# Kernel tuning notes

Measured on AMD Instinct MI355X. Metric: run time of the kernel, lower is better.

The kernel has to match this reference:

```python
"""One inference step (DEPTH = 2 layers) of a chunk-causal hybrid streaming encoder.

Each layer (same math for both request groups, shared parameter arrays):
  h = RMSNorm(x); p = h @ w_in  (one combined input projection, columns split into
      q | k | v of a sliding-window GQA head group and u|v of a chunked gMLP group)
  a = sliding-window (chunk-rounded band) GQA with learned per-head sinks + ALiBi
  m = gMLP spatial gating per 128-position chunk: u * (W_s v + b), W_s chunk-causal masked
  x = x + concat(RMSNorm(a), RMSNorm(m)) @ w_out
  x = x + ConvFFN(RMSNorm(x)):  (gelu(causal_dwconv3(h W_up)) * (h W_gate)) W_down
Final RMSNorm.

Inputs:
  x_prompt       (BATCH, SEQ, D_MODEL)              first SEQ frames of BATCH new streams
  x_sample       (DEC_BATCH, DEC_SEQ, D_MODEL)      next frames of DEC_BATCH running streams
  cache_swa_k    (DEPTH, DEC_BATCH, R, N_KV, HEAD_DIM), R = min(WINDOW, PAST_LEN)
  cache_swa_v    (DEPTH, DEC_BATCH, R, N_KV, HEAD_DIM)
  cache_ffn_conv (DEPTH, DEC_BATCH, CONV_W-1, D_FF)  last up-projected rows of the ConvFFN
Returns the tuple
  (y_prompt        (BATCH, SEQ, D_MODEL),
   y_sample        (DEC_BATCH, DEC_SEQ, D_MODEL),
   prompt_swa_k    (DEPTH, BATCH, WINDOW, N_KV, HEAD_DIM),
   prompt_swa_v    (DEPTH, BATCH, WINDOW, N_KV, HEAD_DIM),
   prompt_ffn_conv (DEPTH, BATCH, CONV_W-1, D_FF),
   sample_swa_k    (DEPTH, DEC_BATCH, R, N_KV, HEAD_DIM),
   sample_swa_v    (DEPTH, DEC_BATCH, R, N_KV, HEAD_DIM),
   sample_ffn_conv (DEPTH, DEC_BATCH, CONV_W-1, D_FF),
   sample_gmlp_v   (DEPTH, DEC_BATCH, DEC_SEQ, D_GMLP))
"""
import jax, jax.numpy as jnp
from jax import lax

D_MODEL = 1024
BATCH = 4
SEQ = 8192
DEPTH = 2
DEC_BATCH = 8
DEC_SEQ = 64
PAST_LEN = 4096

CHUNK = 64
WINDOW = 128
NB_PREV = WINDOW // CHUNK
BAND = (NB_PREV + 1) * CHUNK
HEAD_DIM = 64
D_ATTN = D_MODEL // 2
N_HEADS = D_ATTN // HEAD_DIM
N_KV = 2
REP = N_HEADS // N_KV
D_KV = N_KV * HEAD_DIM
D_GMLP = D_MODEL - D_ATTN
N_GROUPS = 8
GROUP_DIM = D_GMLP // N_GROUPS
TM_CHUNK = 128
D_MIX = D_ATTN + D_GMLP
D_IN = D_ATTN + 2 * D_KV + 2 * D_GMLP
D_FF = 2816
CONV_W = 3
EPS = 1e-6
NEG = -1e30


def _rmsnorm(x, g):
    x32 = x.astype(jnp.float32)
    y = x32 * lax.rsqrt(jnp.mean(x32 * x32, axis=-1, keepdims=True) + EPS)
    return y.astype(x.dtype) * g


def _alibi(nq, nk, offset):
    slopes = jnp.exp2(-8.0 * jnp.arange(1, N_HEADS + 1, dtype=jnp.float32) / N_HEADS)
    dist = jnp.abs(offset + jnp.arange(nq)[:, None] - jnp.arange(nk)[None, :]).astype(jnp.float32)
    return -slopes.reshape(N_KV, REP, 1, 1) * dist


def _sink_attend(q, k, v, bias, sinks):
    s = jnp.einsum('...qkrd,...skd->...krqs', q, k).astype(jnp.float32) * (HEAD_DIM ** -0.5) + bias
    sink = sinks.astype(jnp.float32).reshape(N_KV, REP, 1, 1)
    m = jnp.maximum(jnp.max(s, axis=-1, keepdims=True), sink)
    e = jnp.exp(s - m)
    p = e / (jnp.sum(e, axis=-1, keepdims=True) + jnp.exp(sink - m))
    return jnp.einsum('...krqs,...skd->...qkrd', p.astype(v.dtype), v)


def _swa_prompt(q, k, v, sinks):
    b, s = q.shape[:2]
    nc = s // CHUNK
    qb = q.reshape(b, nc, CHUNK, N_KV, REP, HEAD_DIM)

    def band(t):
        tp = jnp.pad(t, ((0, 0), (WINDOW, 0), (0, 0), (0, 0)))
        tp = tp.reshape(b, nc + NB_PREV, CHUNK, N_KV, HEAD_DIM)
        return jnp.concatenate([tp[:, j:j + nc] for j in range(NB_PREV + 1)], axis=2)

    key_pos = (jnp.arange(nc)[:, None] - NB_PREV) * CHUNK + jnp.arange(BAND)[None, :]
    mask = jnp.where(key_pos >= 0, 0.0, NEG).astype(jnp.float32)[:, None, None, None, :]
    bias = _alibi(CHUNK, BAND, WINDOW) + mask
    o = _sink_attend(qb, band(k), band(v), bias, sinks)
    return o.reshape(b, s, D_ATTN)


def _swa_sample(q, k, v, cache_k, cache_v, sinks):
    b, n = q.shape[:2]
    r = cache_k.shape[1]
    kk = jnp.concatenate([cache_k.astype(k.dtype), k], axis=1)
    vv = jnp.concatenate([cache_v.astype(v.dtype), v], axis=1)
    o = _sink_attend(q.reshape(b, n, N_KV, REP, HEAD_DIM), kk, vv, _alibi(n, r + n, r), sinks)
    return o.reshape(b, n, D_ATTN), kk[:, -r:], vv[:, -r:]


def _gmlp_pre(zp, v_g):
    z = jax.nn.gelu(zp)
    u, v = jnp.split(z, 2, axis=-1)
    lead = u.shape[:-1]
    v = _rmsnorm(v.reshape(*lead, N_GROUPS, GROUP_DIM), v_g.reshape(N_GROUPS, GROUP_DIM))
    return u.reshape(*lead, N_GROUPS, GROUP_DIM), v


def _tm_mask():
    i = jnp.arange(TM_CHUNK)
    return (i[None, :] // CHUNK) <= (i[:, None] // CHUNK)


def _gmlp_prompt(u, v, ws, bias):
    b, s = u.shape[:2]
    nc = s // TM_CHUNK
    ws_m = jnp.where(_tm_mask()[None], ws, 0.0)
    vb = v.reshape(b, nc, TM_CHUNK, N_GROUPS, GROUP_DIM)
    sp = jnp.einsum('gij,bcjgd->bcigd', ws_m, vb) + bias.T[:, :, None]
    return (u.reshape(b, nc, TM_CHUNK, N_GROUPS, GROUP_DIM) * sp).reshape(b, s, D_GMLP)


def _gmlp_sample(u, v, ws, bias):
    b, n = u.shape[:2]
    ws_m = jnp.where(_tm_mask()[:n, :n][None], ws[:, :n, :n], 0.0)
    sp = jnp.einsum('gij,bjgd->bigd', ws_m, v) + bias[:, :n].T[:, :, None]
    return (u * sp).reshape(b, n, D_GMLP), v.reshape(b, n, D_GMLP)


def _split_in(p):
    q, k, v, z = jnp.split(p, [D_ATTN, D_ATTN + D_KV, D_ATTN + 2 * D_KV], axis=-1)
    lead = q.shape[:-1]
    return q, k.reshape(*lead, N_KV, HEAD_DIM), v.reshape(*lead, N_KV, HEAD_DIM), z


def _mix_out(a, m, g_a, g_m, w_out):
    return jnp.concatenate([_rmsnorm(a, g_a), _rmsnorm(m, g_m)], axis=-1) @ w_out


def _conv_ffn(h, prev, w_up, w_gate, conv_w, conv_b, w_down):
    a = h @ w_up
    g = h @ w_gate
    ap = jnp.concatenate([prev.astype(a.dtype), a], axis=1)
    t = a.shape[1]
    c = conv_b
    for j in range(CONV_W):
        c = c + ap[:, j:j + t] * conv_w[j]
    y = (jax.nn.gelu(c) * g) @ w_down
    return y, ap[:, -(CONV_W - 1):]


def setup_inputs(seed: int = 0) -> dict:
    key = jax.random.key(seed)
    ks = jax.random.split(key, 24)
    f = jnp.float32
    r = min(WINDOW, PAST_LEN)
    nrm = lambda k, shape, s: jax.random.normal(k, shape, f) * s
    return {
        'x_prompt': nrm(ks[0], (BATCH, SEQ, D_MODEL), 1.0),
        'x_sample': nrm(ks[1], (DEC_BATCH, DEC_SEQ, D_MODEL), 1.0),
        'cache_swa_k': nrm(ks[2], (DEPTH, DEC_BATCH, r, N_KV, HEAD_DIM), 1.0),
        'cache_swa_v': nrm(ks[3], (DEPTH, DEC_BATCH, r, N_KV, HEAD_DIM), 1.0),
        'cache_ffn_conv': nrm(ks[4], (DEPTH, DEC_BATCH, CONV_W - 1, D_FF), 1.0),
        'norm1_g': 1.0 + nrm(ks[5], (DEPTH, D_MODEL), 0.02),
        'w_in': nrm(ks[6], (DEPTH, D_MODEL, D_IN), D_MODEL ** -0.5),
        'attn_sinks': nrm(ks[7], (DEPTH, N_HEADS), 0.5),
        'gmlp_v_g': 1.0 + nrm(ks[8], (DEPTH, D_GMLP), 0.02),
        'gmlp_ws': nrm(ks[9], (DEPTH, N_GROUPS, TM_CHUNK, TM_CHUNK), TM_CHUNK ** -0.5),
        'gmlp_b': 1.0 + nrm(ks[10], (DEPTH, N_GROUPS, TM_CHUNK), 0.1),
        'attn_out_g': 1.0 + nrm(ks[11], (DEPTH, D_ATTN), 0.02),
        'gmlp_out_g': 1.0 + nrm(ks[12], (DEPTH, D_GMLP), 0.02),
        'w_out': nrm(ks[13], (DEPTH, D_MIX, D_MODEL), D_MIX ** -0.5),
        'norm2_g': 1.0 + nrm(ks[14], (DEPTH, D_MODEL), 0.02),
        'w_up': nrm(ks[15], (DEPTH, D_MODEL, D_FF), D_MODEL ** -0.5),
        'w_gate': nrm(ks[16], (DEPTH, D_MODEL, D_FF), D_MODEL ** -0.5),
        'conv_w': nrm(ks[17], (DEPTH, CONV_W, D_FF), CONV_W ** -0.5),
        'conv_b': nrm(ks[18], (DEPTH, D_FF), 0.01),
        'w_down': nrm(ks[19], (DEPTH, D_FF, D_MODEL), D_FF ** -0.5),
        'final_g': 1.0 + nrm(ks[20], (D_MODEL,), 0.02),
    }


def reference(x_prompt, x_sample, cache_swa_k, cache_swa_v, cache_ffn_conv, norm1_g, w_in,
              attn_sinks, gmlp_v_g, gmlp_ws, gmlp_b, attn_out_g, gmlp_out_g, w_out, norm2_g,
              w_up, w_gate, conv_w, conv_b, w_down, final_g):
    xp, xs = x_prompt, x_sample
    bp = xp.shape[0]
    pk, pv, pc, sk, sv, sc, sg = [], [], [], [], [], [], []
    for l in range(DEPTH):
        q, k, v, z = _split_in(_rmsnorm(xp, norm1_g[l]) @ w_in[l])
        a = _swa_prompt(q, k, v, attn_sinks[l])
        u, gv = _gmlp_pre(z, gmlp_v_g[l])
        m = _gmlp_prompt(u, gv, gmlp_ws[l], gmlp_b[l])
        xp = xp + _mix_out(a, m, attn_out_g[l], gmlp_out_g[l], w_out[l])
        y, c_st = _conv_ffn(_rmsnorm(xp, norm2_g[l]), jnp.zeros((bp, CONV_W - 1, D_FF), xp.dtype),
                            w_up[l], w_gate[l], conv_w[l], conv_b[l], w_down[l])
        xp = xp + y
        pk.append(k[:, -WINDOW:])
        pv.append(v[:, -WINDOW:])
        pc.append(c_st)
        q, k, v, z = _split_in(_rmsnorm(xs, norm1_g[l]) @ w_in[l])
        a, nk, nv = _swa_sample(q, k, v, cache_swa_k[l], cache_swa_v[l], attn_sinks[l])
        u, gv = _gmlp_pre(z, gmlp_v_g[l])
        m, g_st = _gmlp_sample(u, gv, gmlp_ws[l], gmlp_b[l])
        xs = xs + _mix_out(a, m, attn_out_g[l], gmlp_out_g[l], w_out[l])
        y, c_st = _conv_ffn(_rmsnorm(xs, norm2_g[l]), cache_ffn_conv[l],
                            w_up[l], w_gate[l], conv_w[l], conv_b[l], w_down[l])
        xs = xs + y
        sk.append(nk)
        sv.append(nv)
        sc.append(c_st)
        sg.append(g_st)
    y_prompt = _rmsnorm(xp, final_g)
    y_sample = _rmsnorm(xs, final_g)
    return (y_prompt, y_sample, jnp.stack(pk), jnp.stack(pv), jnp.stack(pc),
            jnp.stack(sk), jnp.stack(sv), jnp.stack(sc), jnp.stack(sg))
```

## Files before the change

kernel.hip:

```cpp
#include <hip/hip_runtime.h>
#include <hip/hip_cooperative_groups.h>
#include <cstdio>
#include <cstdint>
namespace cg = cooperative_groups;
#define MK_MULTI 0
namespace pg8 {
#define PG8_LAS __attribute__((address_space(3)))
typedef unsigned short bf16_t;
typedef short bf16x8 __attribute__((ext_vector_type(8)));
typedef float f32x4 __attribute__((ext_vector_type(4)));
typedef unsigned u32x4 __attribute__((ext_vector_type(4)));
constexpr int BM = 256, BK = 64, HALF = 128, HTB = HALF * BK * 2  , STAGE_BYTES = 8 * HTB, NXCD = 8, WGM = 8;

__host__ __device__ __forceinline__ int lds_byte(int r, int c) { const int st = (r >> 4) * 2 + (c >> 5), rr = r & 15, cc = c & 31, ob = rr * 64 + cc * 2; return st * 1024 + (ob ^ (((ob >> 9) & 1) << 5)); }
__host__ __device__ __forceinline__ void stage_rc(int b, int& R, int& C) { const int st = b / 1024, sb = b % 1024, swz = sb ^ (((sb >> 9) & 1) << 5); R = (st >> 1) * 16 + swz / 64; C = (st & 1) * 32 + (swz % 64) / 2; }
__host__ __device__ __forceinline__ int perm32(int rho) { const int n = rho >> 4, i = rho & 15; return 8 * (i >> 2) + 4 * n + (i & 3); }

struct Unit { int pm, pn; };
struct Gemm { const bf16_t* A; const bf16_t* Bt; int M, N, K; };

struct StaticOrder {
    int nM, nN, nwg, G, c;
    __host__ __device__ void init(int M, int N, int G_, int c_) { nM = M / BM; nN = N / BM; nwg = nM * nN; G = G_; c = c_; }
    __host__ __device__ bool next(int i, Unit& u) const {
        const long L = (long)i * G + c; if (L >= nwg) return false;
        int wgid = (int)L; { const int q = nwg / NXCD, r = nwg % NXCD, xcd = wgid % NXCD, off = wgid / NXCD; wgid = (xcd < r ? xcd * (q + 1) : r * (q + 1) + (xcd - r) * q) + off; }
        const int nig = WGM * nN, gid = wgid / nig, fm = gid * WGM, gsz = (nM - fm) < WGM ? (nM - fm) : WGM;
        u.pm = fm + ((wgid % nig) % gsz); u.pn = (wgid % nig) / gsz; return true;
    }
    __device__ __forceinline__ void a_ready(const Unit&) const {}
    __device__ __forceinline__ void done(const Unit&) const {}
};

__device__ __forceinline__ unsigned cvt_pk_bf16(float lo, float hi) { unsigned r; asm volatile("v_cvt_pk_bf16_f32 %0, %1, %2" : "=v"(r) : "v"(lo), "v"(hi)); return r; }
typedef float f32x2 __attribute__((ext_vector_type(2)));
constexpr int MP = 32768, MS = 512, MT = MP + MS, DMODEL = 1024, DIN = 1792, DFF = 2816, SEQ = 8192, DSEQ = 64;
__device__ __forceinline__ float gelu_t(float x) {
    const float u = x * (1.0f + 0.044715f * x * x);
    const float e = __builtin_amdgcn_exp2f(u * (-2.0f * 0.7978845608f * 1.4426950409f));
    return x * __builtin_amdgcn_rcpf(1.0f + e);
}
__device__ __forceinline__ u32x4 pack8(f32x4 v0, f32x4 v1) { u32x4 w; w.x = cvt_pk_bf16(v0[0], v0[1]); w.y = cvt_pk_bf16(v0[2], v0[3]); w.z = cvt_pk_bf16(v1[0], v1[1]); w.w = cvt_pk_bf16(v1[2], v1[3]); return w; }
__device__ __forceinline__ f32x4 gelu4(f32x4 v) { return (f32x4){gelu_t(v[0]), gelu_t(v[1]), gelu_t(v[2]), gelu_t(v[3])}; }

struct EpiIn {
    static constexpr bool PERM = true, AFTER_DRAIN = false;
    bf16_t *Q, *Kb, *Vb, *U, *GV; float *pk, *pv, *sk, *sv;
    __device__ __forceinline__ void operator()(const f32x4 (&acc)[2][2][4][2], const Unit& u, int wr, int wc, int fr, int fq) const {
        const int row0 = u.pm * BM + wr * 64 + fr, pn = u.pn;
        const int cw = wc * 32 + 8 * fq;
#pragma unroll
        for (int ai = 0; ai < 2; ++ai)
#pragma unroll
            for (int m = 0; m < 4; ++m) {
                const int row = row0 + ai * HALF + m * 16;
#pragma unroll
                for (int bj = 0; bj < 2; ++bj) {
                    f32x4 v0 = acc[ai][bj][m][0], v1 = acc[ai][bj][m][1];
                    if (pn < 2) {
                        *(u32x4*)(Q + (size_t)row * 512 + pn * 256 + bj * HALF + cw) = pack8(v0, v1);
                    } else if (pn == 2) {
                        bf16_t* dst = bj == 0 ? Kb : Vb;
                        *(u32x4*)(dst + (size_t)row * 128 + cw) = pack8(v0, v1);
                        float* o = nullptr;
                        if (row < MP) { const int t = row & (SEQ - 1), b = row >> 13; if (t >= SEQ - 128) o = (bj == 0 ? pk : pv) + ((size_t)(b * 128 + (t - (SEQ - 128))) * 128 + cw); }
                        else { const int rs = row - MP, b = rs >> 6, i = rs & 63; o = (bj == 0 ? sk : sv) + ((size_t)(b * 128 + 64 + i) * 128 + cw); }
                        if (o) { *(f32x4*)o = v0; *(f32x4*)(o + 4) = v1; }
                    } else if (pn < 5) {
                        *(u32x4*)(U + (size_t)row * 512 + (pn - 3) * 256 + bj * HALF + cw) = pack8(gelu4(v0), gelu4(v1));
                    } else {
                        *(u32x4*)(GV + (size_t)row * 512 + (pn - 5) * 256 + bj * HALF + cw) = pack8(gelu4(v0), gelu4(v1));
                    }
                }
                asm volatile("" ::: "memory");
            }
    }
};
struct EpiRes {
    static constexpr bool PERM = false, AFTER_DRAIN = false;
    const float* bp; const float* bs; float* X;
    __device__ __forceinline__ void operator()(const f32x4 (&acc)[2][2][4][2], const Unit& u, int wr, int wc, int fr, int fq) const {
        const int row0 = u.pm * BM + wr * 64 + fr; const int col0 = u.pn * BM + wc * 32 + 4 * fq;
        const float* base = (u.pm * BM < MP) ? bp : bs - (size_t)MP * DMODEL;
#pragma unroll
        for (int ai = 0; ai < 2; ++ai)
#pragma unroll
            for (int m = 0; m < 4; ++m) {
                const size_t off = (size_t)(row0 + ai * HALF + m * 16) * DMODEL + col0;
#pragma unroll
                for (int bj = 0; bj < 2; ++bj)
#pragma unroll
                    for (int n = 0; n < 2; ++n) { const f32x4 b = *(const f32x4*)(base + off + bj * HALF + n * 16); *(f32x4*)(X + off + bj * HALF + n * 16) = b + acc[ai][bj][m][n]; }
                asm volatile("" ::: "memory");
            }
    }
};
struct EpiUG {
    static constexpr bool PERM = true, AFTER_DRAIN = false;
    bf16_t *AU, *GG; float *pc, *sc;
    __device__ __forceinline__ void operator()(const f32x4 (&acc)[2][2][4][2], const Unit& u, int wr, int wc, int fr, int fq) const {
        const int row0 = u.pm * BM + wr * 64 + fr; const bool up = u.pn < 11;
        bf16_t* dst = up ? AU : GG; const int colt = (up ? u.pn : u.pn - 11) * BM + wc * 32 + 8 * fq;
#pragma unroll
        for (int ai = 0; ai < 2; ++ai)
#pragma unroll
            for (int m = 0; m < 4; ++m) {
                const int row = row0 + ai * HALF + m * 16;
                float* o = nullptr;
                if (up) {
                    if (row < MP) { const int t = row & (SEQ - 1); if (t >= SEQ - 2) o = pc + (size_t)((row >> 13) * 2 + (t - (SEQ - 2))) * DFF; }
                    else { const int rs = row - MP, i = rs & 63; if (i >= 62) o = sc + (size_t)((rs >> 6) * 2 + (i - 62)) * DFF; }
                }
#pragma unroll
                for (int bj = 0; bj < 2; ++bj) {
                    const f32x4 v0 = acc[ai][bj][m][0], v1 = acc[ai][bj][m][1];
                    *(u32x4*)(dst + (size_t)row * DFF + colt + bj * HALF) = pack8(v0, v1);
                    if (o) { *(f32x4*)(o + colt + bj * HALF) = v0; *(f32x4*)(o + colt + bj * HALF + 4) = v1; }
                }
                asm volatile("" ::: "memory");
            }
    }
};
template <class Epi, class Sched, bool ALIGN_EPI = false, bool SP2 = false>
__device__ __forceinline__ void gemm_phase(PG8_LAS unsigned char* lds, const Gemm g, const Sched& S, const Epi& E) {
    int tid_ = threadIdx.x; asm volatile("" : "+v"(tid_));
    const int tid = tid_, wid = __builtin_amdgcn_readfirstlane(tid >> 6), lane = tid & 63, wr = wid >> 2, wc = wid & 3, fr = lane & 15, fq = lane >> 4;
    const int K = g.K, nt = K / BK;
    unsigned voffA[2], voffB[2];
#pragma unroll
    for (int i = 0; i < 2; ++i) { int R, C; stage_rc(tid * 16 + i * 8192, R, C); const int Rb = Epi::PERM ? ((R & ~31) + perm32(R & 31)) : R;
        voffA[i] = (unsigned)(R * K + C) * 2u; voffB[i] = (unsigned)(Rb * K + C) * 2u; }
    const size_t kstep = (size_t)(BK * 2);
    const size_t hstep = (size_t)HALF * K * 2;
    const size_t tstep = 2 * hstep;
    const unsigned ldsw = (unsigned)wid * 1024u;
    const int aoff = lds_byte(wr * 64 + fr, fq * 8), boff = lds_byte(wc * 32 + fr, fq * 8);
#define PG8_SA(b, h) (((b) * 2 + (h)) * HTB)
#define PG8_SB(b, h) ((4 + (b) * 2 + (h)) * HTB)
#define PG8_STAGE(bufoff, gbase, voff) do { _Pragma("unroll") for (int _i = 0; _i < 2; ++_i) \
        __builtin_amdgcn_global_load_lds((const unsigned*)((const char*)(gbase) + (voff)[_i]), (PG8_LAS unsigned*)(lds + (bufoff) + ldsw + _i * 8192), 16, 0, 0); } while (0)
#define PG8_LDA(dst, b, h) do { _Pragma("unroll") for (int m = 0; m < 4; ++m) _Pragma("unroll") for (int k = 0; k < 2; ++k) dst[m][k] = *(const PG8_LAS bf16x8*)(lds + PG8_SA(b, h) + aoff + m * 2048 + k * 1024); } while (0)
#define PG8_LDB(dst, b, h) do { _Pragma("unroll") for (int n = 0; n < 2; ++n) _Pragma("unroll") for (int k = 0; k < 2; ++k) dst[n][k] = *(const PG8_LAS bf16x8*)(lds + PG8_SB(b, h) + boff + n * 2048 + k * 1024); } while (0)
#define PG8_MMA(ai, bj, At, Bt) do { __builtin_amdgcn_s_setprio(1); _Pragma("unroll") for (int m = 0; m < 4; ++m) _Pragma("unroll") for (int n = 0; n < 2; ++n) _Pragma("unroll") for (int k = 0; k < 2; ++k) \
        acc[ai][bj][m][n] = __builtin_amdgcn_mfma_f32_16x16x32_bf16(Bt[n][k], At[m][k], acc[ai][bj][m][n], 0, 0, 0); __builtin_amdgcn_s_setprio(0); } while (0)
#define PG8_WAIT_V(n) asm volatile("s_waitcnt vmcnt(" #n ")" ::: "memory")
#define PG8_WAIT_L(n) asm volatile("s_waitcnt lgkmcnt(" #n ")" ::: "memory")
#define PG8_BAR __builtin_amdgcn_s_barrier()
#define PG8_SCHED __builtin_amdgcn_sched_barrier(0)
    Unit cur, nxt; int ui = 0;
    if (!S.next(0, cur)) return;
    f32x4 acc[2][2][4][2];
#pragma unroll
    for (int a = 0; a < 2; ++a)
#pragma unroll
        for (int b = 0; b < 2; ++b)
#pragma unroll
            for (int m = 0; m < 4; ++m)
#pragma unroll
                for (int n = 0; n < 2; ++n) acc[a][b][m][n] = (f32x4){0.f, 0.f, 0.f, 0.f};
    bf16x8 At[4][2], B0[2][2], B1[2][2];
    const char* cA = (const char*)g.A + (size_t)cur.pm * tstep; const char* cB = (const char*)g.Bt + (size_t)cur.pn * tstep;
    S.a_ready(cur);
    if constexpr (SP2) {
        PG8_STAGE(PG8_SB(0, 0), cB, voffB); PG8_STAGE(PG8_SB(0, 1), cB + hstep, voffB); PG8_STAGE(PG8_SA(0, 0), cA, voffA); PG8_STAGE(PG8_SA(0, 1), cA + hstep, voffA);
        if (wr == 1) PG8_BAR;
        PG8_WAIT_V(2); PG8_BAR;
        PG8_STAGE(PG8_SB(1, 0), cB + kstep, voffB); PG8_STAGE(PG8_SA(1, 0), cA + kstep, voffA); PG8_STAGE(PG8_SB(1, 1), cB + hstep + kstep, voffB);
        PG8_WAIT_V(6); PG8_BAR;
    } else {
        PG8_STAGE(PG8_SB(0, 0), cB, voffB); PG8_STAGE(PG8_SA(0, 0), cA, voffA); PG8_STAGE(PG8_SB(0, 1), cB + hstep, voffB); PG8_STAGE(PG8_SA(0, 1), cA + hstep, voffA);
        if (wr == 1) PG8_BAR;
        PG8_WAIT_V(4); PG8_BAR;
        PG8_STAGE(PG8_SB(1, 0), cB + kstep, voffB); PG8_STAGE(PG8_SA(1, 0), cA + kstep, voffA); PG8_STAGE(PG8_SB(1, 1), cB + hstep + kstep, voffB);
        PG8_WAIT_V(6); PG8_BAR;
    }
    for (;;) {
        const bool has_next = S.next(ui + 1, nxt);
        const char* nA = has_next ? (const char*)g.A + (size_t)nxt.pm * tstep : cA; const char* nB = has_next ? (const char*)g.Bt + (size_t)nxt.pn * tstep : cB;
        for (int t = 0; t < nt; t += 2) {
            const bool last = (t == nt - 2);
            const char* a1 = cA + (size_t)(t + 1) * kstep;
            const char* a2 = last ? nA : cA + (size_t)(t + 2) * kstep; const char* b2 = last ? nB : cB + (size_t)(t + 2) * kstep;
            const char* a3 = a2 + kstep; const char* b3 = b2 + kstep;
            if (last && has_next) S.a_ready(nxt);
            if constexpr (SP2) {
            PG8_LDB(B0, 0, 0); PG8_LDB(B1, 0, 1); PG8_SCHED; PG8_LDA(At, 0, 0); PG8_STAGE(PG8_SA(1, 1), a1 + hstep, voffA);
            PG8_WAIT_V(8); PG8_WAIT_L(0); PG8_BAR; PG8_MMA(0, 0, At, B0); PG8_MMA(0, 1, At, B1); PG8_BAR; PG8_SCHED;
            PG8_LDA(At, 0, 1); PG8_STAGE(PG8_SB(0, 0), b2, voffB); PG8_STAGE(PG8_SB(0, 1), b2 + hstep, voffB); PG8_STAGE(PG8_SA(0, 0), a2, voffA);
            PG8_WAIT_V(8); PG8_WAIT_L(0); PG8_BAR; PG8_MMA(1, 0, At, B0); PG8_MMA(1, 1, At, B1); PG8_BAR; PG8_SCHED;
            PG8_LDB(B0, 1, 0); PG8_LDB(B1, 1, 1); PG8_SCHED; PG8_LDA(At, 1, 0); PG8_STAGE(PG8_SA(0, 1), a2 + hstep, voffA);
            PG8_WAIT_V(8); PG8_WAIT_L(0); PG8_BAR; PG8_MMA(0, 0, At, B0); PG8_MMA(0, 1, At, B1); PG8_BAR; PG8_SCHED;
            PG8_LDA(At, 1, 1); PG8_STAGE(PG8_SB(1, 0), b3, voffB); PG8_STAGE(PG8_SB(1, 1), b3 + hstep, voffB); PG8_STAGE(PG8_SA(1, 0), a3, voffA);
            PG8_WAIT_V(8); PG8_WAIT_L(0); PG8_BAR; PG8_MMA(1, 0, At, B0); PG8_MMA(1, 1, At, B1); PG8_BAR; PG8_SCHED;
            } else {
            PG8_LDB(B0, 0, 0); PG8_SCHED; PG8_LDA(At, 0, 0); PG8_STAGE(PG8_SA(1, 1), a1 + hstep, voffA);
            PG8_WAIT_L(8); PG8_BAR; PG8_WAIT_L(0); PG8_MMA(0, 0, At, B0); PG8_BAR; PG8_SCHED;
            PG8_LDB(B1, 0, 1); PG8_STAGE(PG8_SB(0, 0), b2, voffB);
            PG8_BAR; PG8_WAIT_L(0); PG8_MMA(0, 1, At, B1); PG8_BAR;
            PG8_LDA(At, 0, 1); PG8_STAGE(PG8_SA(0, 0), a2, voffA);
            PG8_BAR; PG8_WAIT_L(0); PG8_MMA(1, 0, At, B0); PG8_BAR; PG8_SCHED;
            PG8_STAGE(PG8_SB(0, 1), b2 + hstep, voffB);
            PG8_WAIT_V(6); PG8_BAR; PG8_MMA(1, 1, At, B1); PG8_BAR;
            PG8_LDB(B0, 1, 0); PG8_SCHED; PG8_LDA(At, 1, 0); PG8_STAGE(PG8_SA(0, 1), a2 + hstep, voffA);
            PG8_WAIT_L(8); PG8_BAR; PG8_WAIT_L(0); PG8_MMA(0, 0, At, B0); PG8_BAR; PG8_SCHED;
            PG8_LDB(B1, 1, 1); PG8_STAGE(PG8_SB(1, 0), b3, voffB);
            PG8_BAR; PG8_WAIT_L(0); PG8_MMA(0, 1, At, B1); PG8_BAR;
            PG8_LDA(At, 1, 1); PG8_STAGE(PG8_SA(1, 0), a3, voffA);
            PG8_BAR; PG8_WAIT_L(0); PG8_MMA(1, 0, At, B0); PG8_BAR; PG8_SCHED;
            PG8_STAGE(PG8_SB(1, 1), b3 + hstep, voffB);
            PG8_WAIT_V(6); PG8_BAR; PG8_MMA(1, 1, At, B1); PG8_BAR;
            }
        }
        if constexpr (ALIGN_EPI) { if (wr == 0) PG8_BAR; }
        if constexpr (!Epi::AFTER_DRAIN) { E(acc, cur, wr, wc, fr, fq); S.done(cur); }
        if (!has_next) break;
#pragma unroll
        for (int a = 0; a < 2; ++a)
#pragma unroll
            for (int b = 0; b < 2; ++b)
#pragma unroll
                for (int m = 0; m < 4; ++m)
#pragma unroll
                    for (int n = 0; n < 2; ++n) acc[a][b][m][n] = (f32x4){0.f, 0.f, 0.f, 0.f};
        cur = nxt; cA = nA; cB = nB; ++ui;
        if constexpr (ALIGN_EPI) { if (wr == 1) PG8_BAR; }
    }
    PG8_WAIT_V(0);
    if constexpr (!ALIGN_EPI) { if (wr == 0) PG8_BAR; }
    PG8_BAR;
    if constexpr (Epi::AFTER_DRAIN) { E.fused(acc, cur, wr, wc, fr, fq, lds, wid, lane); S.done(cur); }
#undef PG8_SA
#undef PG8_SB
#undef PG8_STAGE
#undef PG8_LDA
#undef PG8_LDB
#undef PG8_MMA
#undef PG8_WAIT_V
#undef PG8_WAIT_L
#undef PG8_BAR
#undef PG8_SCHED
}
}
#define LAS __attribute__((address_space(3)))
using pg8::bf16_t; using pg8::bf16x8; using pg8::f32x4; using pg8::u32x4; using pg8::cvt_pk_bf16;
using pg8::MP; using pg8::MS; using pg8::MT; using pg8::DMODEL; using pg8::DIN; using pg8::DFF; using pg8::SEQ;
typedef float f32x16 __attribute__((ext_vector_type(16)));
typedef unsigned u32x2 __attribute__((ext_vector_type(2)));
constexpr int NWAVES = 8, NTHR = 512;
constexpr int LDS_BYTES = 147456;
constexpr float EPS = 1e-6f, LOG2E = 1.4426950408889634f;
constexpr size_t MiB = 1u << 20;
constexpr size_t WS_WIN = 1 * MiB, WS_WOUT = 8 * MiB, WS_WUG = 12 * MiB, WS_WDN = 34 * MiB, WS_WSB = 45 * MiB, WS_H = 46 * MiB, WS_R2 = 111 * MiB;
constexpr size_t SZ_Q = (size_t)MT * 512 * 2, SZ_KV = (size_t)MT * 128 * 2, SZ_AM = (size_t)MT * 1024 * 2, SZ_FF = (size_t)MT * DFF * 2;
constexpr size_t WS_Q = WS_R2, WS_K = WS_Q + SZ_Q, WS_V = WS_K + SZ_KV, WS_U = WS_V + SZ_KV, WS_GV = WS_U + SZ_Q, WS_AM = WS_GV + SZ_Q;
constexpr size_t WS_AU = WS_R2, WS_GG = WS_AU + SZ_FF, WS_END = WS_GG + SZ_FF;
static_assert(WS_AM + SZ_AM <= WS_END && WS_END <= 512 * MiB, "ws map");
constexpr size_t O_YP = 0, O_YS = 33554432, O_PK = 34078720, O_PV = 34209792, O_PC = 34340864, O_SK = 34385920, O_SV = 34648064, O_SC = 34910208, O_SG = 35000320;

struct Params { const float* in[21]; float* out; unsigned char* ws; int ph_lo, ph_hi; };
enum { I_XP = 0, I_XS, I_CK, I_CV, I_CC, I_N1G, I_WIN, I_SINK, I_VG, I_WS, I_GB, I_AOG, I_GOG, I_WOUT, I_N2G, I_WUP, I_WGATE, I_CW, I_CB, I_WDN, I_FG };

__device__ __forceinline__ float wave_sum(float v) {
#pragma unroll
    for (int o = 1; o < 64; o <<= 1) v += __shfl_xor(v, o);
    return v;
}
__device__ __forceinline__ float bf2f(unsigned short b) { return __uint_as_float((unsigned)b << 16); }
__device__ __forceinline__ int crow(int r, int hi) { return (r & 3) + 8 * (r >> 2) + 4 * hi; }
#define LDS_WAIT() asm volatile("s_waitcnt lgkmcnt(0)" ::: "memory")
constexpr int CW_BAR = 4096;
constexpr int LDS_BARST = LDS_BYTES - 64;
#define XB_TMO      128
#define XB_XCNT(j)  (256  + 64 * (j))
#define XB_XSUB(j)  (1280 + 64 * (j))
#define XB_XGEN(j)  (2304 + 64 * (j))
#define XB_TOP      3328
#define XB_TOPGEN   3392
#define XCD_BAR_WORDS 3456
#define XB_SPIN_CAP (1u << 18)

__device__ __forceinline__ unsigned xb_ld(unsigned* p)              { return __hip_atomic_load(p, __ATOMIC_RELAXED, __HIP_MEMORY_SCOPE_AGENT); }
__device__ __forceinline__ unsigned xb_add(unsigned* p, unsigned v) { return __hip_atomic_fetch_add(p, v, __ATOMIC_RELAXED, __HIP_MEMORY_SCOPE_AGENT); }
__device__ __forceinline__ unsigned xb_xcc_id() { return (unsigned)__builtin_amdgcn_s_getreg((3 << 11) | 20) & 0xFu; }
#define XB_SPIN(cond, bar) do { unsigned _sp = 0; while (cond) { __builtin_amdgcn_s_sleep(1); \
    if ((++_sp & 255u) == 0u) { if (xb_ld(&(bar)[XB_TMO])) break; if (_sp > XB_SPIN_CAP) { atomicAdd(&(bar)[XB_TMO], 1u); break; } } } } while (0)

struct XcdBarrier {
    unsigned* bar; unsigned x;
    volatile LAS unsigned* st;
};

__device__ __forceinline__ XcdBarrier xcd_barrier_post(unsigned* bar, volatile LAS unsigned* st) {
    XcdBarrier b; b.bar = bar; b.x = xb_xcc_id(); b.st = st;
    if (threadIdx.x == 0) (void)xb_add(&bar[XB_XCNT(b.x)], 1u);
    return b;
}
__device__ __forceinline__ void xcd_barrier_complete(unsigned* bar, unsigned x, unsigned& nloc, unsigned& nx) {
    const unsigned G = gridDim.x * gridDim.y * gridDim.z;
    unsigned sum, cnt, mine, sp = 0u;
    for (;;) {
        sum = 0u; cnt = 0u; mine = 0u;
#pragma unroll
        for (unsigned j = 0; j < 16; ++j) { const unsigned c = xb_ld(&bar[XB_XCNT(j)]); sum += c; cnt += (c > 0u) ? 1u : 0u; mine = (j == x) ? c : mine; }
        if (sum == G) break;
        __builtin_amdgcn_s_sleep(1);
        if ((++sp & 255u) == 0u) { if (xb_ld(&bar[XB_TMO])) break; if (sp > XB_SPIN_CAP) { atomicAdd(&bar[XB_TMO], 1u); break; } }
    }
    nloc = mine > 0u ? mine : 1u; nx = cnt > 0u ? cnt : 1u;
}

__device__ __forceinline__ void xcd_barrier(const XcdBarrier& b) {
    asm volatile("s_waitcnt vmcnt(0)" ::: "memory");
    __syncthreads();
    if (threadIdx.x == 0) {
        unsigned* bar = b.bar;
        __builtin_amdgcn_s_waitcnt(0);
        unsigned nloc = b.st[0], nx = b.st[1];
        if (nloc == 0u) { xcd_barrier_complete(bar, b.x, nloc, nx); b.st[0] = nloc; b.st[1] = nx; }
        const unsigned old = xb_add(&bar[XB_XSUB(b.x)], 1u);
        const unsigned gen = old / nloc;
        if (old + 1u == (gen + 1u) * nloc) {
            __builtin_amdgcn_fence(__ATOMIC_RELEASE, "agent");
            asm volatile("s_waitcnt vmcnt(0)" ::: "memory");
            const unsigned og = xb_add(&bar[XB_TOP], 1u);
            const unsigned tg = og / nx;
            if (og + 1u == (tg + 1u) * nx) xb_add(&bar[XB_TOPGEN], 1u);
            else XB_SPIN(xb_ld(&bar[XB_TOPGEN]) == tg, bar);
            __builtin_amdgcn_fence(__ATOMIC_ACQUIRE, "agent");
            xb_add(&bar[XB_XGEN(b.x)], 1u);
            asm volatile("s_waitcnt vmcnt(0)" ::: "memory");
        } else {
            XB_SPIN(xb_ld(&bar[XB_XGEN(b.x)]) == gen, bar);
            __builtin_amdgcn_fence(__ATOMIC_ACQUIRE, "agent");
            asm volatile("s_waitcnt vmcnt(0)" ::: "memory");
        }
    }
    __syncthreads();
}


__device__ __forceinline__ void p0_transpose_item(const float* W, int K, int N, bf16_t* WT, int row_off, LAS float* scr, int item, int lane) {
    const int nblk = N / 32, kb = item / nblk, nb = item % nblk, k0 = 64 * kb, n0 = 32 * nb;
#pragma unroll 8
    for (int i = 0; i < 32; ++i) { const int kk = 2 * i + (lane >> 5); scr[kk * 33 + (lane & 31)] = W[(size_t)(k0 + kk) * N + n0 + (lane & 31)]; }
    LDS_WAIT();
    const int c = lane & 7;
#pragma unroll
    for (int j = 0; j < 4; ++j) { const int n = (lane >> 3) + 8 * j; const LAS float* s = scr + (8 * c) * 33 + n;
        u32x4 o; o.x = cvt_pk_bf16(s[0 * 33], s[1 * 33]); o.y = cvt_pk_bf16(s[2 * 33], s[3 * 33]); o.z = cvt_pk_bf16(s[4 * 33], s[5 * 33]); o.w = cvt_pk_bf16(s[6 * 33], s[7 * 33]);
        *(u32x4*)(WT + (size_t)(row_off + n0 + n) * K + k0 + 8 * c) = o; }
    LDS_WAIT();
}
__device__ __forceinline__ void p0_prologue(const Params& P, LAS unsigned char* lds, int G) {
    int tid_ = threadIdx.x; asm volatile("" : "+v"(tid_)); const int tid = tid_, lane = tid & 63, wave = tid >> 6;
    LAS float* scr = (LAS float*)(lds + wave * 16384);
    const int gw = blockIdx.x * NWAVES + wave, NGW = G * NWAVES;
    constexpr int I_IN = 16 * (DIN / 32), I_OUT = 16 * 32, I_UP = 16 * (DFF / 32), I_DN = (DFF / 64) * 32, I_L = I_IN + I_OUT + 2 * I_UP + I_DN;
    for (int it = gw; it < 2 * I_L; it += NGW) {
        const int l = it / I_L; int r = it % I_L;
        bf16_t* win = (bf16_t*)(P.ws + WS_WIN) + (size_t)l * DIN * 1024; bf16_t* wout = (bf16_t*)(P.ws + WS_WOUT) + (size_t)l * 1024 * 1024;
        bf16_t* wug = (bf16_t*)(P.ws + WS_WUG) + (size_t)l * 2 * DFF * 1024; bf16_t* wdn = (bf16_t*)(P.ws + WS_WDN) + (size_t)l * 1024 * DFF;
        if (r < I_IN) { p0_transpose_item(P.in[I_WIN] + (size_t)l * 1024 * DIN, 1024, DIN, win, 0, scr, r, lane); continue; } r -= I_IN;
        if (r < I_OUT) { p0_transpose_item(P.in[I_WOUT] + (size_t)l * 1024 * 1024, 1024, 1024, wout, 0, scr, r, lane); continue; } r -= I_OUT;
        if (r < I_UP) { p0_transpose_item(P.in[I_WUP] + (size_t)l * 1024 * DFF, 1024, DFF, wug, 0, scr, r, lane); continue; } r -= I_UP;
        if (r < I_UP) { p0_transpose_item(P.in[I_WGATE] + (size_t)l * 1024 * DFF, 1024, DFF, wug, DFF, scr, r, lane); continue; } r -= I_UP;
        p0_transpose_item(P.in[I_WDN] + (size_t)l * DFF * 1024, DFF, 1024, wdn, 0, scr, r, lane);
    }
    const int gt = blockIdx.x * NTHR + tid, NGT = G * NTHR;
    bf16_t* wsb = (bf16_t*)(P.ws + WS_WSB);
    for (int i = gt; i < 2 * 8 * 128 * 128 / 4; i += NGT) { const f32x4 v = *(const f32x4*)(P.in[I_WS] + (size_t)i * 4); u32x2 o; o.x = cvt_pk_bf16(v[0], v[1]); o.y = cvt_pk_bf16(v[2], v[3]); *(u32x2*)(wsb + (size_t)i * 4) = o; }
    for (int i = gt; i < 2 * 8 * 64 * 128 / 4; i += NGT) { const int e = i * 4, c = e & 127, r = (e >> 7) & 63, lb = e >> 13; const size_t src = ((size_t)lb * 128 + 64 + r) * 128 + c, dst = ((size_t)lb * 128 + r) * 128 + c;
        *(f32x4*)(P.out + O_SK + dst) = *(const f32x4*)(P.in[I_CK] + src); *(f32x4*)(P.out + O_SV + dst) = *(const f32x4*)(P.in[I_CV] + src); }
}
template <bool TO_BF16> __device__ __forceinline__ void norm_rows(const float* xp, const float* xs, const float* g, bf16_t* H, float* O, int G) {
    int tid_ = threadIdx.x; asm volatile("" : "+v"(tid_)); const int tid = tid_, lane = tid & 63, wave = tid >> 6; const int gw = blockIdx.x * NWAVES + wave, NGW = G * NWAVES;
    f32x4 gv[4];
#pragma unroll
    for (int j = 0; j < 4; ++j) gv[j] = *(const f32x4*)(g + 4 * lane + 256 * j);
    for (int m = gw; m < MT; m += NGW) {
        const float* xr = (m < MP) ? xp + (size_t)m * DMODEL : xs + (size_t)(m - MP) * DMODEL;
        f32x4 v[4]; float s = 0.f;
#pragma unroll
        for (int j = 0; j < 4; ++j) { v[j] = *(const f32x4*)(xr + 4 * lane + 256 * j); s += (v[j][0] * v[j][0] + v[j][1] * v[j][1]) + (v[j][2] * v[j][2] + v[j][3] * v[j][3]); }
        const float rstd = __builtin_amdgcn_rsqf(wave_sum(s) * (1.f / DMODEL) + EPS);
#pragma unroll
        for (int j = 0; j < 4; ++j) { const f32x4 y = v[j] * rstd * gv[j];
            if (TO_BF16) { u32x2 o; o.x = cvt_pk_bf16(y[0], y[1]); o.y = cvt_pk_bf16(y[2], y[3]); *(u32x2*)(H + (size_t)m * DMODEL + 4 * lane + 256 * j) = o; }
            else *(f32x4*)(O + (size_t)m * DMODEL + 4 * lane + 256 * j) = y; }
    }
}
__device__ __forceinline__ void store_t(bf16_t* AM, size_t row, int col0, int hi, const f32x16 (&o)[2], float rstd, const float* gain) {
#pragma unroll
    for (int db = 0; db < 2; ++db)
#pragma unroll
        for (int rq = 0; rq < 4; ++rq) { const int c = col0 + 32 * db + 8 * rq + 4 * hi; const f32x4 gg = *(const f32x4*)(gain + c);
            u32x2 w; w.x = cvt_pk_bf16(o[db][4 * rq] * rstd * gg[0], o[db][4 * rq + 1] * rstd * gg[1]); w.y = cvt_pk_bf16(o[db][4 * rq + 2] * rstd * gg[2], o[db][4 * rq + 3] * rstd * gg[3]);
            *(u32x2*)(AM + row * 1024 + c) = w; }
}
constexpr int KS_STRIDE = 144, VT_STRIDE = 400;
constexpr int AT_KS = 0, AT_VT = 2 * 192 * KS_STRIDE, AT_SS = AT_VT + 2 * 64 * VT_STRIDE;
__device__ __forceinline__ void attn_item(const Params& P, LAS unsigned char* lds, int l, bool smp, int b, int c) {
    int tid_ = threadIdx.x; asm volatile("" : "+v"(tid_)); const int tid = tid_, lane = tid & 63, h = __builtin_amdgcn_readfirstlane(tid >> 6), r32 = lane & 31, hi = lane >> 5;
    const bf16_t* Q = (const bf16_t*)(P.ws + WS_Q); const bf16_t* Kb = (const bf16_t*)(P.ws + WS_K); const bf16_t* Vb = (const bf16_t*)(P.ws + WS_V); bf16_t* AM = (bf16_t*)(P.ws + WS_AM);
    const size_t rowbase = smp ? (size_t)MP + b * 64 : (size_t)b * SEQ + c * 64;
#pragma unroll 2
    for (int it = 0; it < 6; ++it) {
        const int idx = tid + it * NTHR, key = idx >> 4, ch = idx & 15, kvh = ch >> 3, d0 = (ch & 7) * 8;
        u32x4 kk = (u32x4){0u, 0u, 0u, 0u}, vv = kk;
        if (smp && key < 128) {
            const size_t src = (((size_t)(l * 8 + b) * 128 + key) * 2 + kvh) * 64 + d0;
            const f32x4 a0 = *(const f32x4*)(P.in[I_CK] + src), a1 = *(const f32x4*)(P.in[I_CK] + src + 4), b0 = *(const f32x4*)(P.in[I_CV] + src), b1 = *(const f32x4*)(P.in[I_CV] + src + 4);
            kk = pg8::pack8(a0, a1); vv = pg8::pack8(b0, b1);
        } else {
            long row = -1;
            if (smp) row = (long)MP + b * 64 + (key - 128); else { const int tok = (c - 2) * 64 + key; if (tok >= 0) row = (long)b * SEQ + tok; }
            if (row >= 0) { kk = *(const u32x4*)(Kb + row * 128 + ch * 8); vv = *(const u32x4*)(Vb + row * 128 + ch * 8); }
        }
        *(LAS u32x4*)(lds + AT_KS + (kvh * 192 + key) * KS_STRIDE + d0 * 2) = kk;
        LAS unsigned short* vt = (LAS unsigned short*)(lds + AT_VT + (kvh * 64 + d0) * VT_STRIDE + key * 2);
#pragma unroll
        for (int e = 0; e < 4; ++e) { const unsigned w = vv[e]; vt[(2 * e) * (VT_STRIDE / 2)] = (unsigned short)(w & 0xffffu); vt[(2 * e + 1) * (VT_STRIDE / 2)] = (unsigned short)(w >> 16); }
    }
    __syncthreads();
    const int kvh = h >> 2;
    const float slope = __builtin_amdgcn_exp2f(-(float)(h + 1)), sink = P.in[I_SINK][l * 8 + h];
    const float* ga = P.in[I_AOG] + l * 512;
#pragma unroll 1
    for (int qb = 0; qb < 2; ++qb) {
        bf16x8 qf[4];
        const bf16_t* qp = Q + (rowbase + 32 * qb + r32) * 512 + h * 64 + hi * 8;
#pragma unroll
        for (int ds = 0; ds < 4; ++ds) qf[ds] = *(const bf16x8*)(qp + ds * 16);
        f32x16 s[6];
#pragma unroll
        for (int kb = 0; kb < 6; ++kb) {
            s[kb] = (f32x16){};
#pragma unroll
            for (int ds = 0; ds < 4; ++ds) { const bf16x8 kf = *(const LAS bf16x8*)(lds + AT_KS + (kvh * 192 + 32 * kb + r32) * KS_STRIDE + (ds * 16 + hi * 8) * 2);
                s[kb] = __builtin_amdgcn_mfma_f32_32x32x16_bf16(kf, qf[ds], s[kb], 0, 0, 0); }
            asm volatile("" ::: "memory");
        }
        const int iq = 32 * qb + r32; const int jmin = smp ? 0 : (2 - c) * 64;
        float mx = -3.0e38f;
#pragma unroll
        for (int kb = 0; kb < 6; ++kb)
#pragma unroll
            for (int r = 0; r < 16; ++r) { const int j = 32 * kb + crow(r, hi); const int dd = 128 + iq - j; const float dist = (float)(dd < 0 ? -dd : dd);
                float v = s[kb][r] * 0.125f - slope * dist; if (j < jmin) v = -1.0e30f; s[kb][r] = v; mx = fmaxf(mx, v); }
        mx = fmaxf(mx, __shfl_xor(mx, 32)); mx = fmaxf(mx, sink);
        float sum = 0.f;
#pragma unroll
        for (int kb = 0; kb < 6; ++kb)
#pragma unroll
            for (int r = 0; r < 16; ++r) { const float e = __builtin_amdgcn_exp2f((s[kb][r] - mx) * LOG2E); s[kb][r] = e; sum += e; }
        sum += __shfl_xor(sum, 32);
        const float inv = 1.0f / (sum + __builtin_amdgcn_exp2f((sink - mx) * LOG2E));
        f32x16 oacc[2]; oacc[0] = (f32x16){}; oacc[1] = (f32x16){};
#pragma unroll
        for (int kb = 0; kb < 6; ++kb)
#pragma unroll
            for (int sl = 0; sl < 2; ++sl) {
                u32x4 pw; pw.x = cvt_pk_bf16(s[kb][8 * sl + 0], s[kb][8 * sl + 1]); pw.y = cvt_pk_bf16(s[kb][8 * sl + 2], s[kb][8 * sl + 3]); pw.z = cvt_pk_bf16(s[kb][8 * sl + 4], s[kb][8 * sl + 5]); pw.w = cvt_pk_bf16(s[kb][8 * sl + 6], s[kb][8 * sl + 7]);
                const bf16x8 pf = __builtin_bit_cast(bf16x8, pw);
#pragma unroll
                for (int db = 0; db < 2; ++db) {
                    const LAS unsigned char* vp = lds + AT_VT + (kvh * 64 + 32 * db + r32) * VT_STRIDE + (32 * kb + 16 * sl + 4 * hi) * 2;
                    const u32x2 lo = *(const LAS u32x2*)vp, hh = *(const LAS u32x2*)(vp + 16);
                    const bf16x8 vf = __builtin_bit_cast(bf16x8, (u32x4){lo.x, lo.y, hh.x, hh.y});
                    oacc[db] = __builtin_amdgcn_mfma_f32_32x32x16_bf16(vf, pf, oacc[db], 0, 0, 0);
                }
                asm volatile("" ::: "memory");
            }
        float ss = 0.f;
#pragma unroll
        for (int db = 0; db < 2; ++db) { oacc[db] = oacc[db] * inv;
#pragma unroll
            for (int r = 0; r < 16; ++r) ss += oacc[db][r] * oacc[db][r]; }
        ss += __shfl_xor(ss, 32);
        LAS float* SS = (LAS float*)(lds + AT_SS) + qb * 256;
        if (hi == 0) SS[r32 * 8 + h] = ss;
        __syncthreads();
        const LAS f32x4* sp = (const LAS f32x4*)SS + r32 * 2; const f32x4 a = sp[0], bq = sp[1];
        const float tot = (a[0] + a[1]) + (a[2] + a[3]) + (bq[0] + bq[1]) + (bq[2] + bq[3]);
        store_t(AM, rowbase + 32 * qb + r32, h * 64, hi, oacc, __builtin_amdgcn_rsqf(tot * (1.f / 512.f) + EPS), ga);
    }
    __syncthreads();
}
constexpr int GM_VSTRIDE = 272, GM_WAVE = 64 * GM_VSTRIDE, GM_SS = 8 * GM_WAVE;
static_assert(GM_SS + 4096 <= LDS_BYTES && AT_SS + 2048 <= LDS_BYTES, "lds");
__device__ __forceinline__ void gmlp_item(const Params& P, LAS unsigned char* lds, int l, bool smp, int b, int c) {
    int tid_ = threadIdx.x; asm volatile("" : "+v"(tid_)); const int tid = tid_, lane = tid & 63, g = __builtin_amdgcn_readfirstlane(tid >> 6), r32 = lane & 31, hi = lane >> 5;
    const bf16_t* U = (const bf16_t*)(P.ws + WS_U); const bf16_t* GV = (const bf16_t*)(P.ws + WS_GV); bf16_t* AM = (bf16_t*)(P.ws + WS_AM);
    const bf16_t* Wg = (const bf16_t*)(P.ws + WS_WSB) + (size_t)(l * 8 + g) * 128 * 128;
    const size_t rowbase = smp ? (size_t)MP + b * 64 : (size_t)b * SEQ + c * 128;
    const int n = smp ? 64 : 128, nib = n >> 5;
    LAS unsigned char* vt = lds + g * GM_WAVE;
    {
        const int ch = lane & 7; const float* vg = P.in[I_VG] + l * 512 + g * 64 + ch * 8; const f32x4 g0 = *(const f32x4*)vg, g1 = *(const f32x4*)(vg + 4);
        for (int it = 0; it < n / 8; ++it) {
            const int j = it * 8 + (lane >> 3);
            const u32x4 raw = *(const u32x4*)(GV + (rowbase + j) * 512 + g * 64 + ch * 8);
            float x[8];
#pragma unroll
            for (int e = 0; e < 4; ++e) { x[2 * e] = __uint_as_float(raw[e] << 16); x[2 * e + 1] = __uint_as_float(raw[e] & 0xffff0000u); }
            float ss = 0.f;
#pragma unroll
            for (int e = 0; e < 8; ++e) ss += x[e] * x[e];
            ss += __shfl_xor(ss, 1); ss += __shfl_xor(ss, 2); ss += __shfl_xor(ss, 4);
            const float rstd = __builtin_amdgcn_rsqf(ss * (1.f / 64.f) + EPS);
#pragma unroll
            for (int e = 0; e < 4; ++e) { x[e] = x[e] * rstd * g0[e]; x[4 + e] = x[4 + e] * rstd * g1[e]; }
            if (smp) { float* o = P.out + O_SG + ((size_t)(l * 8 + b) * 64 + j) * 512 + g * 64 + ch * 8; *(f32x4*)o = (f32x4){x[0], x[1], x[2], x[3]}; *(f32x4*)(o + 4) = (f32x4){x[4], x[5], x[6], x[7]}; }
            LAS unsigned short* w = (LAS unsigned short*)(vt + (ch * 8) * GM_VSTRIDE + j * 2);
#pragma unroll
            for (int e = 0; e < 4; ++e) { const unsigned pk = cvt_pk_bf16(x[2 * e], x[2 * e + 1]); w[(2 * e) * (GM_VSTRIDE / 2)] = (unsigned short)(pk & 0xffffu); w[(2 * e + 1) * (GM_VSTRIDE / 2)] = (unsigned short)(pk >> 16); }
        }
        LDS_WAIT();
    }
    const float* gb = P.in[I_GB] + (size_t)(l * 8 + g) * 128;
    const float* gm = P.in[I_GOG] + l * 512;
#pragma unroll 1
    for (int ib = 0; ib < nib; ++ib) {
        f32x16 macc[2]; macc[0] = (f32x16){}; macc[1] = (f32x16){};
        const int i = 32 * ib + r32; const int nk = ib < 2 ? 4 : 8;
        const bf16_t* wp = Wg + (size_t)i * 128 + hi * 8;
#pragma unroll 4
        for (int ks = 0; ks < nk; ++ks) {
            const bf16x8 wf = *(const bf16x8*)(wp + ks * 16);
            const bf16x8 v0 = *(const LAS bf16x8*)(vt + r32 * GM_VSTRIDE + (16 * ks + 8 * hi) * 2), v1 = *(const LAS bf16x8*)(vt + (32 + r32) * GM_VSTRIDE + (16 * ks + 8 * hi) * 2);
            macc[0] = __builtin_amdgcn_mfma_f32_32x32x16_bf16(v0, wf, macc[0], 0, 0, 0); macc[1] = __builtin_amdgcn_mfma_f32_32x32x16_bf16(v1, wf, macc[1], 0, 0, 0);
        }
        const float bias = gb[i]; const bf16_t* up = U + (rowbase + i) * 512 + g * 64 + 4 * hi;
        float ss = 0.f;
#pragma unroll
        for (int db = 0; db < 2; ++db)
#pragma unroll
            for (int rq = 0; rq < 4; ++rq) { const u32x2 uu = *(const u32x2*)(up + 32 * db + 8 * rq);
                const float u0 = __uint_as_float(uu.x << 16), u1 = __uint_as_float(uu.x & 0xffff0000u), u2 = __uint_as_float(uu.y << 16), u3 = __uint_as_float(uu.y & 0xffff0000u);
                f32x16& a = macc[db];
                a[4 * rq] = (a[4 * rq] + bias) * u0; a[4 * rq + 1] = (a[4 * rq + 1] + bias) * u1; a[4 * rq + 2] = (a[4 * rq + 2] + bias) * u2; a[4 * rq + 3] = (a[4 * rq + 3] + bias) * u3;
                ss += (a[4 * rq] * a[4 * rq] + a[4 * rq + 1] * a[4 * rq + 1]) + (a[4 * rq + 2] * a[4 * rq + 2] + a[4 * rq + 3] * a[4 * rq + 3]); }
        ss += __shfl_xor(ss, 32);
        LAS float* SS = (LAS float*)(lds + GM_SS) + (ib & 1) * 256;
        if (hi == 0) SS[r32 * 8 + g] = ss;
        __syncthreads();
        const LAS f32x4* sp = (const LAS f32x4*)SS + r32 * 2; const f32x4 a = sp[0], bq = sp[1];
        const float tot = (a[0] + a[1]) + (a[2] + a[3]) + (bq[0] + bq[1]) + (bq[2] + bq[3]);
        store_t(AM + 512, rowbase + i, g * 64, hi, macc, __builtin_amdgcn_rsqf(tot * (1.f / 512.f) + EPS), gm);
    }
    __syncthreads();
}
__device__ __forceinline__ void conv_phase(const Params& P, int l, int G) {
    int tid_ = threadIdx.x; asm volatile("" : "+v"(tid_)); const int tid = tid_, lane = tid & 63, wave = tid >> 6; const int gw = blockIdx.x * NWAVES + wave, NGW = G * NWAVES;
    const bf16_t* AU = (const bf16_t*)(P.ws + WS_AU); bf16_t* GG = (bf16_t*)(P.ws + WS_GG);
    const float* cw = P.in[I_CW] + (size_t)l * 3 * DFF; const float* cb = P.in[I_CB] + (size_t)l * DFF;
    constexpr int NSEG = MT / 64, NCG = 6;
    for (int it = gw; it < NSEG * NCG; it += NGW) {
        const int seg = it / NCG, cgp = it % NCG, chunk = cgp * 64 + lane;
        if (chunk >= DFF / 8) continue;
        const int col = chunk * 8; const size_t r0 = (size_t)seg * 64;
        float w0[8], w1[8], w2[8], bb[8], p2[8], p1[8];
#pragma unroll
        for (int e = 0; e < 8; ++e) { w0[e] = cw[col + e]; w1[e] = cw[DFF + col + e]; w2[e] = cw[2 * DFF + col + e]; bb[e] = cb[col + e]; p2[e] = 0.f; p1[e] = 0.f; }
        if (r0 >= MP) { const int bs = (int)(r0 - MP) >> 6; const float* cc = P.in[I_CC] + ((size_t)(l * 8 + bs) * 2) * DFF + col;
#pragma unroll
            for (int e = 0; e < 8; ++e) { p2[e] = cc[e]; p1[e] = cc[DFF + e]; } }
        else if ((r0 & (SEQ - 1)) != 0) { const u32x4 a2 = *(const u32x4*)(AU + (r0 - 2) * DFF + col), a1 = *(const u32x4*)(AU + (r0 - 1) * DFF + col);
#pragma unroll
            for (int e = 0; e < 4; ++e) { p2[2 * e] = __uint_as_float(a2[e] << 16); p2[2 * e + 1] = __uint_as_float(a2[e] & 0xffff0000u); p1[2 * e] = __uint_as_float(a1[e] << 16); p1[2 * e + 1] = __uint_as_float(a1[e] & 0xffff0000u); } }
#pragma unroll 2
        for (int t = 0; t < 64; ++t) {
            const u32x4 ar = *(const u32x4*)(AU + (r0 + t) * DFF + col), gr = *(const u32x4*)(GG + (r0 + t) * DFF + col);
            float a[8], gg[8], y[8];
#pragma unroll
            for (int e = 0; e < 4; ++e) { a[2 * e] = __uint_as_float(ar[e] << 16); a[2 * e + 1] = __uint_as_float(ar[e] & 0xffff0000u); gg[2 * e] = __uint_as_float(gr[e] << 16); gg[2 * e + 1] = __uint_as_float(gr[e] & 0xffff0000u); }
#pragma unroll
            for (int e = 0; e < 8; ++e) { const float cv = bb[e] + p2[e] * w0[e] + p1[e] * w1[e] + a[e] * w2[e]; y[e] = pg8::gelu_t(cv) * gg[e]; p2[e] = p1[e]; p1[e] = a[e]; }
            u32x4 o; o.x = cvt_pk_bf16(y[0], y[1]); o.y = cvt_pk_bf16(y[2], y[3]); o.z = cvt_pk_bf16(y[4], y[5]); o.w = cvt_pk_bf16(y[6], y[7]);
            *(u32x4*)(GG + (r0 + t) * DFF + col) = o;
        }
    }
}
#ifndef MK_MULTI
#define MK_MULTI 0
#endif
constexpr int PH_PER_LAYER = 8, N_PHASES = 2 + 2 * PH_PER_LAYER;

__global__ void __launch_bounds__(NTHR, 2) mega_fwd(Params P) {
    extern __shared__ __attribute__((aligned(16))) unsigned char lds_raw[];
    LAS unsigned char* lds = (LAS unsigned char*)lds_raw;
    const int G = gridDim.x;
    float* X = P.out;
    bf16_t* H = (bf16_t*)(P.ws + WS_H);
#if MK_MULTI
#define SEAM() do {} while (0)
#else
    cg::grid_group grid = cg::this_grid();
    unsigned* barw = (unsigned*)P.ws + CW_BAR;
    volatile LAS unsigned* barst = (volatile LAS unsigned*)(lds + LDS_BARST);
    if (blockIdx.x == 0) for (int i = threadIdx.x; i < XCD_BAR_WORDS; i += NTHR) __hip_atomic_store(barw + i, 0u, __ATOMIC_RELAXED, __HIP_MEMORY_SCOPE_AGENT);
    if (threadIdx.x < 2) barst[threadIdx.x] = 0u;
    __syncthreads();
    XcdBarrier bar; bar.bar = barw; bar.x = 0; bar.st = barst;
    bool bar_ready = false;
#define SEAM() do { if (!bar_ready) { grid.sync(); bar = xcd_barrier_post(barw, barst); bar_ready = true; } else xcd_barrier(bar); } while (0)
#endif
#define IN(k) (P.ph_lo <= (k) && (k) < P.ph_hi)
#define END(k) do { if ((k) + 1 < P.ph_hi) SEAM(); } while (0)
    if (IN(0)) { p0_prologue(P, lds, G); END(0); }
#pragma unroll 1
    for (int l = 0; l < 2; ++l) {
        const int pb = 1 + l * PH_PER_LAYER;
        const float* xp = l == 0 ? P.in[I_XP] : X; const float* xs = l == 0 ? P.in[I_XS] : X + (size_t)MP * DMODEL;
        if (IN(pb + 0)) { norm_rows<true>(xp, xs, P.in[I_N1G] + l * 1024, H, nullptr, G); END(pb + 0); }
        if (IN(pb + 1)) {
            pg8::Gemm g{H, (const bf16_t*)(P.ws + WS_WIN) + (size_t)l * DIN * 1024, MT, DIN, 1024}; pg8::StaticOrder S; S.init(MT, DIN, G, (int)blockIdx.x);
            pg8::EpiIn E{(bf16_t*)(P.ws + WS_Q), (bf16_t*)(P.ws + WS_K), (bf16_t*)(P.ws + WS_V), (bf16_t*)(P.ws + WS_U), (bf16_t*)(P.ws + WS_GV),
                         P.out + O_PK + (size_t)l * 4 * 128 * 128, P.out + O_PV + (size_t)l * 4 * 128 * 128, P.out + O_SK + (size_t)l * 8 * 128 * 128, P.out + O_SV + (size_t)l * 8 * 128 * 128};
            pg8::gemm_phase<pg8::EpiIn, pg8::StaticOrder, true, true>(lds, g, S, E);
            END(pb + 1);
        }
        if (IN(pb + 2)) {
            for (int it = blockIdx.x; it < 784; it += G) {
                if (it < 520) { const bool smp = it >= 512; attn_item(P, lds, l, smp, smp ? it - 512 : it >> 7, smp ? 0 : it & 127); }
                else { const bool smp = it >= 776; gmlp_item(P, lds, l, smp, smp ? it - 776 : (it - 520) >> 6, smp ? 0 : (it - 520) & 63); }
            }
            END(pb + 2);
        }
        if (IN(pb + 3)) {
            pg8::Gemm g{(const bf16_t*)(P.ws + WS_AM), (const bf16_t*)(P.ws + WS_WOUT) + (size_t)l * 1024 * 1024, MT, 1024, 1024}; pg8::StaticOrder S; S.init(MT, 1024, G, (int)blockIdx.x);
            pg8::EpiRes E{xp, xs, X};
            pg8::gemm_phase<pg8::EpiRes, pg8::StaticOrder, true, true>(lds, g, S, E);
            END(pb + 3);
        }
        if (IN(pb + 4)) { norm_rows<true>(X, X + (size_t)MP * DMODEL, P.in[I_N2G] + l * 1024, H, nullptr, G); END(pb + 4); }
        if (IN(pb + 5)) {
            pg8::Gemm g{H, (const bf16_t*)(P.ws + WS_WUG) + (size_t)l * 2 * DFF * 1024, MT, 2 * DFF, 1024}; pg8::StaticOrder S; S.init(MT, 2 * DFF, G, (int)blockIdx.x);
            pg8::EpiUG E{(bf16_t*)(P.ws + WS_AU), (bf16_t*)(P.ws + WS_GG), P.out + O_PC + (size_t)l * 4 * 2 * DFF, P.out + O_SC + (size_t)l * 8 * 2 * DFF};
            pg8::gemm_phase<pg8::EpiUG, pg8::StaticOrder, true, true>(lds, g, S, E);
            END(pb + 5);
        }
        if (IN(pb + 6)) { conv_phase(P, l, G); END(pb + 6); }
        if (IN(pb + 7)) {
            pg8::Gemm g{(const bf16_t*)(P.ws + WS_GG), (const bf16_t*)(P.ws + WS_WDN) + (size_t)l * 1024 * DFF, MT, 1024, DFF}; pg8::StaticOrder S; S.init(MT, 1024, G, (int)blockIdx.x);
            pg8::EpiRes E{X, X + (size_t)MP * DMODEL, X};
            pg8::gemm_phase<pg8::EpiRes, pg8::StaticOrder, true, true>(lds, g, S, E);
            END(pb + 7);
        }
    }
    if (IN(N_PHASES - 1)) norm_rows<false>(X, X + (size_t)MP * DMODEL, P.in[I_FG], nullptr, X, G);
#undef IN
#undef END
#undef SEAM
}

extern "C" void kernel_launch(void* const* d_in, const int* in_sizes, int n_in, void* d_out, int out_size, void* d_ws, size_t ws_size, hipStream_t stream) {
    static int grid = 0;
    if (grid == 0) {
        int dev = 0, cus = 0, per_cu = 0;
        if (n_in != 21 || ws_size < WS_END) { fprintf(stderr, "kernel_launch: unexpected n_in %d / ws_size %zu (need %zu)\n", n_in, ws_size, (size_t)WS_END); grid = -1; return; }
        hipGetDevice(&dev); hipDeviceGetAttribute(&cus, hipDeviceAttributeMultiprocessorCount, dev);
        if (hipFuncSetAttribute((const void*)mega_fwd, hipFuncAttributeMaxDynamicSharedMemorySize, LDS_BYTES) != hipSuccess) { fprintf(stderr, "kernel_launch: hipFuncSetAttribute failed\n"); grid = -1; return; }
        if (hipOccupancyMaxActiveBlocksPerMultiprocessor(&per_cu, (const void*)mega_fwd, NTHR, LDS_BYTES) != hipSuccess || per_cu < 1) { fprintf(stderr, "kernel_launch: occupancy query says %d\n", per_cu); per_cu = 1; }
        (void)hipGetLastError();
        grid = cus * per_cu;
        fprintf(stderr, "kernel_launch: grid %d (cus %d x %d)\n", grid, cus, per_cu);
    }
    if (grid < 0) return;
    Params p{};
    for (int i = 0; i < 21; ++i) p.in[i] = (const float*)d_in[i];
    p.out = (float*)d_out; p.ws = (unsigned char*)d_ws;
#if MK_MULTI
    for (int k = 0; k < N_PHASES; ++k) { p.ph_lo = k; p.ph_hi = k + 1; hipLaunchKernelGGL(mega_fwd, dim3(grid), dim3(NTHR), LDS_BYTES, stream, p); }
#else
    p.ph_lo = 0; p.ph_hi = N_PHASES;
    void* args[] = {&p};
    hipError_t e = hipLaunchCooperativeKernel((const void*)mega_fwd, dim3(grid), dim3(NTHR), args, LDS_BYTES, stream);
    if (e != hipSuccess) fprintf(stderr, "kernel_launch: cooperative launch failed: %s (grid %d)\n", hipGetErrorString(e), grid);
#endif
}
```

Measured before the change: 2.523 ms.

## Fold RMSNorm into GEMM epilogues and fuse ConvFFN conv/gelu into up-projection

Removes the standalone RMSNorm phases. The norm gains are folded into the transposed weights, and per-row sum-of-squares are accumulated atomically in the residual GEMM epilogues, which also emit a bf16 copy of x. The row rstd is then applied in the next GEMM's epilogue. The up/gate weights are interleaved so that one epilogue performs the causal depthwise conv (DPP row shifts plus an LDS halo), the gelu and the gate multiply, removing the separate conv phase and the AU/GG round trip. A small fix phase recomputes the first two rows of each tile from saved side buffers. This trades fewer grid-wide barriers and less memory traffic for heavier epilogues and atomics.

```diff
diff --git a/kernel.hip b/kernel.hip
--- a/kernel.hip
+++ b/kernel.hip
@@ -45,7 +45,7 @@
 
 struct EpiIn {
     static constexpr bool PERM = true, AFTER_DRAIN = false;
-    bf16_t *Q, *Kb, *Vb, *U, *GV; float *pk, *pv, *sk, *sv;
+    bf16_t *Q, *Kb, *Vb, *U, *GV; float *pk, *pv, *sk, *sv; const float* ss;
     __device__ __forceinline__ void operator()(const f32x4 (&acc)[2][2][4][2], const Unit& u, int wr, int wc, int fr, int fq) const {
         const int row0 = u.pm * BM + wr * 64 + fr, pn = u.pn;
         const int cw = wc * 32 + 8 * fq;
@@ -54,9 +54,10 @@
 #pragma unroll
             for (int m = 0; m < 4; ++m) {
                 const int row = row0 + ai * HALF + m * 16;
+                const float rstd = __builtin_amdgcn_rsqf(ss[row] * (1.f / 1024.f) + 1e-6f);
 #pragma unroll
                 for (int bj = 0; bj < 2; ++bj) {
-                    f32x4 v0 = acc[ai][bj][m][0], v1 = acc[ai][bj][m][1];
+                    f32x4 v0 = acc[ai][bj][m][0] * rstd, v1 = acc[ai][bj][m][1] * rstd;
                     if (pn < 2) {
                         *(u32x4*)(Q + (size_t)row * 512 + pn * 256 + bj * HALF + cw) = pack8(v0, v1);
                     } else if (pn == 2) {
@@ -76,49 +77,84 @@
             }
     }
 };
-struct EpiRes {
-    static constexpr bool PERM = false, AFTER_DRAIN = false;
-    const float* bp; const float* bs; float* X;
+struct EpiRes2 {
+    static constexpr bool PERM = true, AFTER_DRAIN = false;
+    const float* bp; const float* bs; float* X; bf16_t* XB; float* ss;
     __device__ __forceinline__ void operator()(const f32x4 (&acc)[2][2][4][2], const Unit& u, int wr, int wc, int fr, int fq) const {
-        const int row0 = u.pm * BM + wr * 64 + fr; const int col0 = u.pn * BM + wc * 32 + 4 * fq;
+        const int row0 = u.pm * BM + wr * 64 + fr; const int col0 = u.pn * BM + wc * 32 + 8 * fq;
         const float* base = (u.pm * BM < MP) ? bp : bs - (size_t)MP * DMODEL;
 #pragma unroll
         for (int ai = 0; ai < 2; ++ai)
 #pragma unroll
             for (int m = 0; m < 4; ++m) {
-                const size_t off = (size_t)(row0 + ai * HALF + m * 16) * DMODEL + col0;
-#pragma unroll
-                for (int bj = 0; bj < 2; ++bj)
-#pragma unroll
-                    for (int n = 0; n < 2; ++n) { const f32x4 b = *(const f32x4*)(base + off + bj * HALF + n * 16); *(f32x4*)(X + off + bj * HALF + n * 16) = b + acc[ai][bj][m][n]; }
+                const int row = row0 + ai * HALF + m * 16; const size_t off = (size_t)row * DMODEL + col0;
+                float s = 0.f;
+#pragma unroll
+                for (int bj = 0; bj < 2; ++bj) {
+                    const f32x4 x0 = *(const f32x4*)(base + off + bj * HALF) + acc[ai][bj][m][0], x1 = *(const f32x4*)(base + off + bj * HALF + 4) + acc[ai][bj][m][1];
+                    *(f32x4*)(X + off + bj * HALF) = x0; *(f32x4*)(X + off + bj * HALF + 4) = x1;
+                    *(u32x4*)(XB + off + bj * HALF) = pack8(x0, x1);
+                    s += ((x0[0] * x0[0] + x0[1] * x0[1]) + (x0[2] * x0[2] + x0[3] * x0[3])) + ((x1[0] * x1[0] + x1[1] * x1[1]) + (x1[2] * x1[2] + x1[3] * x1[3]));
+                }
+                s += __shfl_xor(s, 16); s += __shfl_xor(s, 32);
+                if (fq == 0) (void)__hip_atomic_fetch_add(ss + row, s, __ATOMIC_RELAXED, __HIP_MEMORY_SCOPE_AGENT);
                 asm volatile("" ::: "memory");
             }
     }
 };
-struct EpiUG {
+template <int CTRL> __device__ __forceinline__ float dpp_f(float v) { return __int_as_float(__builtin_amdgcn_update_dpp(0, __float_as_int(v), CTRL, 0xf, 0xf, false)); }
+template <int CTRL> __device__ __forceinline__ f32x4 dpp4(f32x4 v) { return (f32x4){dpp_f<CTRL>(v[0]), dpp_f<CTRL>(v[1]), dpp_f<CTRL>(v[2]), dpp_f<CTRL>(v[3])}; }
+struct EpiUG2 {
     static constexpr bool PERM = true, AFTER_DRAIN = false;
-    bf16_t *AU, *GG; float *pc, *sc;
-    __device__ __forceinline__ void operator()(const f32x4 (&acc)[2][2][4][2], const Unit& u, int wr, int wc, int fr, int fq) const {
-        const int row0 = u.pm * BM + wr * 64 + fr; const bool up = u.pn < 11;
-        bf16_t* dst = up ? AU : GG; const int colt = (up ? u.pn : u.pn - 11) * BM + wc * 32 + 8 * fq;
+    bf16_t* HM; const float* ss; const float* cw; const float* cb; const float* cc; float *pc, *sc, *AL, *AF, *GF; PG8_LAS unsigned char* halo;
+    __device__ __forceinline__ void operator()(f32x4 (&acc)[2][2][4][2], const Unit& u, int wr, int wc, int fr, int fq) const {
+        const int row0 = u.pm * BM + wr * 64 + fr; const int cl = wc * 32 + 8 * fq, col = u.pn * HALF + cl;
+        const bool smp = u.pm >= MP / BM;
 #pragma unroll
         for (int ai = 0; ai < 2; ++ai)
+#pragma unroll
+            for (int m = 0; m < 4; ++m) { const float rstd = __builtin_amdgcn_rsqf(ss[row0 + ai * HALF + m * 16] * (1.f / 1024.f) + 1e-6f);
+                acc[ai][0][m][0] *= rstd; acc[ai][0][m][1] *= rstd; acc[ai][1][m][0] *= rstd; acc[ai][1][m][1] *= rstd; }
+        if (fr >= 14) {
+#pragma unroll
+            for (int ai = 0; ai < 2; ++ai) {
+                const f32x4 v0 = acc[ai][0][3][0], v1 = acc[ai][0][3][1];
+                PG8_LAS float* hp = (PG8_LAS float*)halo + ((2 * ai + wr) * 2 + (fr - 14)) * HALF + cl; *(PG8_LAS f32x4*)hp = v0; *(PG8_LAS f32x4*)(hp + 4) = v1;
+                const int row = row0 + ai * HALF + 48;
+                if (smp) { const int rs = row - MP; float* o = sc + (size_t)((rs >> 6) * 2 + (fr - 14)) * DFF + col; *(f32x4*)o = v0; *(f32x4*)(o + 4) = v1; }
+                else if (ai == 1 && wr == 1) { float* o = AL + (size_t)(u.pm * 2 + (fr - 14)) * DFF + col; *(f32x4*)o = v0; *(f32x4*)(o + 4) = v1;
+                    if ((u.pm & 31) == 31) { float* o2 = pc + (size_t)((u.pm >> 5) * 2 + (fr - 14)) * DFF + col; *(f32x4*)o2 = v0; *(f32x4*)(o2 + 4) = v1; } }
+            }
+        }
+        if (!smp && wr == 0 && fr < 2) { float* o = AF + (size_t)(u.pm * 2 + fr) * DFF + col; *(f32x4*)o = acc[0][0][0][0]; *(f32x4*)(o + 4) = acc[0][0][0][1];
+            float* o2 = GF + (size_t)(u.pm * 2 + fr) * DFF + col; *(f32x4*)o2 = acc[0][1][0][0]; *(f32x4*)(o2 + 4) = acc[0][1][0][1]; }
+        asm volatile("s_waitcnt lgkmcnt(0)" ::: "memory"); __builtin_amdgcn_s_barrier(); asm volatile("" ::: "memory");
+        f32x4 w0[2], w1[2], w2[2], bb[2];
+#pragma unroll
+        for (int n = 0; n < 2; ++n) { w0[n] = *(const f32x4*)(cw + col + 4 * n); w1[n] = *(const f32x4*)(cw + DFF + col + 4 * n); w2[n] = *(const f32x4*)(cw + 2 * DFF + col + 4 * n); bb[n] = *(const f32x4*)(cb + col + 4 * n); }
+#pragma unroll
+        for (int ai = 0; ai < 2; ++ai) {
+            const int gi = 2 * ai + wr;
+            f32x4 t0 = (f32x4){0.f, 0.f, 0.f, 0.f}, t1 = t0;
+            if (smp) { const float* cp = cc + (size_t)(((u.pm - MP / BM) * 4 + gi) * 2 + (fr & 1)) * DFF + col; t0 = *(const f32x4*)cp; t1 = *(const f32x4*)(cp + 4); }
+            else if (gi > 0) { const PG8_LAS float* hp = (const PG8_LAS float*)halo + ((gi - 1) * 2 + (fr & 1)) * HALF + cl; t0 = *(const PG8_LAS f32x4*)hp; t1 = *(const PG8_LAS f32x4*)(hp + 4); }
+            f32x4 x1p[2], x2p[2];
+            x1p[0] = dpp4<0x121>(t0); x1p[1] = dpp4<0x121>(t1); x2p[0] = dpp4<0x122>(t0); x2p[1] = dpp4<0x122>(t1);
 #pragma unroll
             for (int m = 0; m < 4; ++m) {
                 const int row = row0 + ai * HALF + m * 16;
-                float* o = nullptr;
-                if (up) {
-                    if (row < MP) { const int t = row & (SEQ - 1); if (t >= SEQ - 2) o = pc + (size_t)((row >> 13) * 2 + (t - (SEQ - 2))) * DFF; }
-                    else { const int rs = row - MP, i = rs & 63; if (i >= 62) o = sc + (size_t)((rs >> 6) * 2 + (i - 62)) * DFF; }
+                f32x4 y[2];
+#pragma unroll
+                for (int n = 0; n < 2; ++n) {
+                    const f32x4 a = acc[ai][0][m][n], x1 = dpp4<0x121>(a), x2 = dpp4<0x122>(a);
+                    const f32x4 p1 = fr >= 1 ? x1 : x1p[n], p2 = fr >= 2 ? x2 : x2p[n];
+                    x1p[n] = x1; x2p[n] = x2;
+                    const f32x4 cv = bb[n] + w0[n] * p2 + w1[n] * p1 + w2[n] * a;
+                    y[n] = gelu4(cv) * acc[ai][1][m][n];
                 }
-#pragma unroll
-                for (int bj = 0; bj < 2; ++bj) {
-                    const f32x4 v0 = acc[ai][bj][m][0], v1 = acc[ai][bj][m][1];
-                    *(u32x4*)(dst + (size_t)row * DFF + colt + bj * HALF) = pack8(v0, v1);
-                    if (o) { *(f32x4*)(o + colt + bj * HALF) = v0; *(f32x4*)(o + colt + bj * HALF + 4) = v1; }
-                }
-                asm volatile("" ::: "memory");
+                *(u32x4*)(HM + (size_t)row * DFF + col) = pack8(y[0], y[1]);
             }
+        }
     }
 };
 template <class Epi, class Sched, bool ALIGN_EPI = false, bool SP2 = false>
@@ -250,11 +286,12 @@
 constexpr int LDS_BYTES = 147456;
 constexpr float EPS = 1e-6f, LOG2E = 1.4426950408889634f;
 constexpr size_t MiB = 1u << 20;
-constexpr size_t WS_WIN = 1 * MiB, WS_WOUT = 8 * MiB, WS_WUG = 12 * MiB, WS_WDN = 34 * MiB, WS_WSB = 45 * MiB, WS_H = 46 * MiB, WS_R2 = 111 * MiB;
-constexpr size_t SZ_Q = (size_t)MT * 512 * 2, SZ_KV = (size_t)MT * 128 * 2, SZ_AM = (size_t)MT * 1024 * 2, SZ_FF = (size_t)MT * DFF * 2;
+constexpr size_t WS_WIN = 1 * MiB, WS_WOUT = 8 * MiB, WS_WUG = 12 * MiB, WS_WDN = 34 * MiB, WS_WSB = 45 * MiB, WS_SS = 46 * MiB, WS_HALO = 47 * MiB, WS_H = 56 * MiB, WS_R2 = 121 * MiB;
+constexpr size_t SZ_Q = (size_t)MT * 512 * 2, SZ_KV = (size_t)MT * 128 * 2, SZ_AM = (size_t)MT * 1024 * 2, SZ_FF = (size_t)MT * DFF * 2, SZ_SIDE = (size_t)128 * 2 * DFF * 4;
 constexpr size_t WS_Q = WS_R2, WS_K = WS_Q + SZ_Q, WS_V = WS_K + SZ_KV, WS_U = WS_V + SZ_KV, WS_GV = WS_U + SZ_Q, WS_AM = WS_GV + SZ_Q;
-constexpr size_t WS_AU = WS_R2, WS_GG = WS_AU + SZ_FF, WS_END = WS_GG + SZ_FF;
-static_assert(WS_AM + SZ_AM <= WS_END && WS_END <= 512 * MiB, "ws map");
+constexpr size_t WS_HM = WS_R2, WS_END = WS_AM + SZ_AM;
+constexpr size_t WS_AL = WS_HALO, WS_AF = WS_AL + SZ_SIDE, WS_GF = WS_AF + SZ_SIDE;
+static_assert(WS_HM + SZ_FF <= WS_END + SZ_FF && WS_END <= 512 * MiB && WS_GF + SZ_SIDE <= WS_H && 5 * (size_t)MT * 4 <= MiB, "ws map");
 constexpr size_t O_YP = 0, O_YS = 33554432, O_PK = 34078720, O_PV = 34209792, O_PC = 34340864, O_SK = 34385920, O_SV = 34648064, O_SC = 34910208, O_SG = 35000320;
 
 struct Params { const float* in[21]; float* out; unsigned char* ws; int ph_lo, ph_hi; };
@@ -339,16 +376,16 @@
 }
 
 
-__device__ __forceinline__ void p0_transpose_item(const float* W, int K, int N, bf16_t* WT, int row_off, LAS float* scr, int item, int lane) {
-    const int nblk = N / 32, kb = item / nblk, nb = item % nblk, k0 = 64 * kb, n0 = 32 * nb;
+__device__ __forceinline__ void p0_transpose_item(const float* W, int K, int N, bf16_t* WT, int dst_row0, LAS float* scr, int kb, int nb, int lane, const float* gk) {
+    const int k0 = 64 * kb, n0 = 32 * nb;
 #pragma unroll 8
-    for (int i = 0; i < 32; ++i) { const int kk = 2 * i + (lane >> 5); scr[kk * 33 + (lane & 31)] = W[(size_t)(k0 + kk) * N + n0 + (lane & 31)]; }
+    for (int i = 0; i < 32; ++i) { const int kk = 2 * i + (lane >> 5); const float gs = gk ? gk[k0 + kk] : 1.0f; scr[kk * 33 + (lane & 31)] = W[(size_t)(k0 + kk) * N + n0 + (lane & 31)] * gs; }
     LDS_WAIT();
     const int c = lane & 7;
 #pragma unroll
     for (int j = 0; j < 4; ++j) { const int n = (lane >> 3) + 8 * j; const LAS float* s = scr + (8 * c) * 33 + n;
         u32x4 o; o.x = cvt_pk_bf16(s[0 * 33], s[1 * 33]); o.y = cvt_pk_bf16(s[2 * 33], s[3 * 33]); o.z = cvt_pk_bf16(s[4 * 33], s[5 * 33]); o.w = cvt_pk_bf16(s[6 * 33], s[7 * 33]);
-        *(u32x4*)(WT + (size_t)(row_off + n0 + n) * K + k0 + 8 * c) = o; }
+        *(u32x4*)(WT + (size_t)(dst_row0 + n) * K + k0 + 8 * c) = o; }
     LDS_WAIT();
 }
 __device__ __forceinline__ void p0_prologue(const Params& P, LAS unsigned char* lds, int G) {
@@ -360,17 +397,28 @@
         const int l = it / I_L; int r = it % I_L;
         bf16_t* win = (bf16_t*)(P.ws + WS_WIN) + (size_t)l * DIN * 1024; bf16_t* wout = (bf16_t*)(P.ws + WS_WOUT) + (size_t)l * 1024 * 1024;
         bf16_t* wug = (bf16_t*)(P.ws + WS_WUG) + (size_t)l * 2 * DFF * 1024; bf16_t* wdn = (bf16_t*)(P.ws + WS_WDN) + (size_t)l * 1024 * DFF;
-        if (r < I_IN) { p0_transpose_item(P.in[I_WIN] + (size_t)l * 1024 * DIN, 1024, DIN, win, 0, scr, r, lane); continue; } r -= I_IN;
-        if (r < I_OUT) { p0_transpose_item(P.in[I_WOUT] + (size_t)l * 1024 * 1024, 1024, 1024, wout, 0, scr, r, lane); continue; } r -= I_OUT;
-        if (r < I_UP) { p0_transpose_item(P.in[I_WUP] + (size_t)l * 1024 * DFF, 1024, DFF, wug, 0, scr, r, lane); continue; } r -= I_UP;
-        if (r < I_UP) { p0_transpose_item(P.in[I_WGATE] + (size_t)l * 1024 * DFF, 1024, DFF, wug, DFF, scr, r, lane); continue; } r -= I_UP;
-        p0_transpose_item(P.in[I_WDN] + (size_t)l * DFF * 1024, DFF, 1024, wdn, 0, scr, r, lane);
+        if (r < I_IN) { const int nblk = DIN / 32, kb = r / nblk, nb = r % nblk; p0_transpose_item(P.in[I_WIN] + (size_t)l * 1024 * DIN, 1024, DIN, win, 32 * nb, scr, kb, nb, lane, P.in[I_N1G] + l * 1024); continue; } r -= I_IN;
+        if (r < I_OUT) { const int kb = r / 32, nb = r % 32; p0_transpose_item(P.in[I_WOUT] + (size_t)l * 1024 * 1024, 1024, 1024, wout, 32 * nb, scr, kb, nb, lane, nullptr); continue; } r -= I_OUT;
+        if (r < 2 * I_UP) { const int gate = r >= I_UP ? 1 : 0; r -= gate * I_UP; const int nblk = DFF / 32, kb = r / nblk, nb = r % nblk, n0 = 32 * nb;
+            p0_transpose_item(P.in[gate ? I_WGATE : I_WUP] + (size_t)l * 1024 * DFF, 1024, DFF, wug, 256 * (n0 >> 7) + (n0 & 127) + 128 * gate, scr, kb, nb, lane, P.in[I_N2G] + l * 1024); continue; } r -= 2 * I_UP;
+        { const int kb = r / 32, nb = r % 32; p0_transpose_item(P.in[I_WDN] + (size_t)l * DFF * 1024, DFF, 1024, wdn, 32 * nb, scr, kb, nb, lane, nullptr); }
     }
     const int gt = blockIdx.x * NTHR + tid, NGT = G * NTHR;
     bf16_t* wsb = (bf16_t*)(P.ws + WS_WSB);
     for (int i = gt; i < 2 * 8 * 128 * 128 / 4; i += NGT) { const f32x4 v = *(const f32x4*)(P.in[I_WS] + (size_t)i * 4); u32x2 o; o.x = cvt_pk_bf16(v[0], v[1]); o.y = cvt_pk_bf16(v[2], v[3]); *(u32x2*)(wsb + (size_t)i * 4) = o; }
     for (int i = gt; i < 2 * 8 * 64 * 128 / 4; i += NGT) { const int e = i * 4, c = e & 127, r = (e >> 7) & 63, lb = e >> 13; const size_t src = ((size_t)lb * 128 + 64 + r) * 128 + c, dst = ((size_t)lb * 128 + r) * 128 + c;
         *(f32x4*)(P.out + O_SK + dst) = *(const f32x4*)(P.in[I_CK] + src); *(f32x4*)(P.out + O_SV + dst) = *(const f32x4*)(P.in[I_CV] + src); }
+    float* ssb = (float*)(P.ws + WS_SS);
+    for (int i = gt; i < 4 * MT / 4; i += NGT) *(f32x4*)(ssb + MT + (size_t)i * 4) = (f32x4){0.f, 0.f, 0.f, 0.f};
+    bf16_t* XB = (bf16_t*)(P.ws + WS_H);
+    for (int m = gw; m < MT; m += NGW) {
+        const float* xr = (m < MP) ? P.in[I_XP] + (size_t)m * DMODEL : P.in[I_XS] + (size_t)(m - MP) * DMODEL;
+        float sq = 0.f;
+#pragma unroll
+        for (int j = 0; j < 4; ++j) { const f32x4 v = *(const f32x4*)(xr + 4 * lane + 256 * j); sq += (v[0] * v[0] + v[1] * v[1]) + (v[2] * v[2] + v[3] * v[3]);
+            u32x2 o; o.x = cvt_pk_bf16(v[0], v[1]); o.y = cvt_pk_bf16(v[2], v[3]); *(u32x2*)(XB + (size_t)m * DMODEL + 4 * lane + 256 * j) = o; }
+        sq = wave_sum(sq); if (lane == 0) ssb[m] = sq;
+    }
 }
 template <bool TO_BF16> __device__ __forceinline__ void norm_rows(const float* xp, const float* xs, const float* g, bf16_t* H, float* O, int G) {
     int tid_ = threadIdx.x; asm volatile("" : "+v"(tid_)); const int tid = tid_, lane = tid & 63, wave = tid >> 6; const int gw = blockIdx.x * NWAVES + wave, NGW = G * NWAVES;
@@ -550,41 +598,24 @@
     }
     __syncthreads();
 }
-__device__ __forceinline__ void conv_phase(const Params& P, int l, int G) {
-    int tid_ = threadIdx.x; asm volatile("" : "+v"(tid_)); const int tid = tid_, lane = tid & 63, wave = tid >> 6; const int gw = blockIdx.x * NWAVES + wave, NGW = G * NWAVES;
-    const bf16_t* AU = (const bf16_t*)(P.ws + WS_AU); bf16_t* GG = (bf16_t*)(P.ws + WS_GG);
+__device__ __forceinline__ void fix_phase(const Params& P, int l, int G) {
+    int tid_ = threadIdx.x; asm volatile("" : "+v"(tid_)); const int gt = blockIdx.x * NTHR + tid_, NGT = G * NTHR;
+    const float* AL = (const float*)(P.ws + WS_AL); const float* AF = (const float*)(P.ws + WS_AF); const float* GF = (const float*)(P.ws + WS_GF); bf16_t* HM = (bf16_t*)(P.ws + WS_HM);
     const float* cw = P.in[I_CW] + (size_t)l * 3 * DFF; const float* cb = P.in[I_CB] + (size_t)l * DFF;
-    constexpr int NSEG = MT / 64, NCG = 6;
-    for (int it = gw; it < NSEG * NCG; it += NGW) {
-        const int seg = it / NCG, cgp = it % NCG, chunk = cgp * 64 + lane;
-        if (chunk >= DFF / 8) continue;
-        const int col = chunk * 8; const size_t r0 = (size_t)seg * 64;
-        float w0[8], w1[8], w2[8], bb[8], p2[8], p1[8];
-#pragma unroll
-        for (int e = 0; e < 8; ++e) { w0[e] = cw[col + e]; w1[e] = cw[DFF + col + e]; w2[e] = cw[2 * DFF + col + e]; bb[e] = cb[col + e]; p2[e] = 0.f; p1[e] = 0.f; }
-        if (r0 >= MP) { const int bs = (int)(r0 - MP) >> 6; const float* cc = P.in[I_CC] + ((size_t)(l * 8 + bs) * 2) * DFF + col;
-#pragma unroll
-            for (int e = 0; e < 8; ++e) { p2[e] = cc[e]; p1[e] = cc[DFF + e]; } }
-        else if ((r0 & (SEQ - 1)) != 0) { const u32x4 a2 = *(const u32x4*)(AU + (r0 - 2) * DFF + col), a1 = *(const u32x4*)(AU + (r0 - 1) * DFF + col);
-#pragma unroll
-            for (int e = 0; e < 4; ++e) { p2[2 * e] = __uint_as_float(a2[e] << 16); p2[2 * e + 1] = __uint_as_float(a2[e] & 0xffff0000u); p1[2 * e] = __uint_as_float(a1[e] << 16); p1[2 * e + 1] = __uint_as_float(a1[e] & 0xffff0000u); } }
-#pragma unroll 2
-        for (int t = 0; t < 64; ++t) {
-            const u32x4 ar = *(const u32x4*)(AU + (r0 + t) * DFF + col), gr = *(const u32x4*)(GG + (r0 + t) * DFF + col);
-            float a[8], gg[8], y[8];
-#pragma unroll
-            for (int e = 0; e < 4; ++e) { a[2 * e] = __uint_as_float(ar[e] << 16); a[2 * e + 1] = __uint_as_float(ar[e] & 0xffff0000u); gg[2 * e] = __uint_as_float(gr[e] << 16); gg[2 * e + 1] = __uint_as_float(gr[e] & 0xffff0000u); }
-#pragma unroll
-            for (int e = 0; e < 8; ++e) { const float cv = bb[e] + p2[e] * w0[e] + p1[e] * w1[e] + a[e] * w2[e]; y[e] = pg8::gelu_t(cv) * gg[e]; p2[e] = p1[e]; p1[e] = a[e]; }
-            u32x4 o; o.x = cvt_pk_bf16(y[0], y[1]); o.y = cvt_pk_bf16(y[2], y[3]); o.z = cvt_pk_bf16(y[4], y[5]); o.w = cvt_pk_bf16(y[6], y[7]);
-            *(u32x4*)(GG + (r0 + t) * DFF + col) = o;
-        }
+    for (int i = gt; i < 128 * DFF; i += NGT) {
+        const int pm = i / DFF, col = i - pm * DFF;
+        float l0 = 0.f, l1 = 0.f;
+        if ((pm & 31) != 0) { l0 = AL[(size_t)((pm - 1) * 2) * DFF + col]; l1 = AL[(size_t)((pm - 1) * 2 + 1) * DFF + col]; }
+        const float a0 = AF[(size_t)(pm * 2) * DFF + col], a1 = AF[(size_t)(pm * 2 + 1) * DFF + col], g0 = GF[(size_t)(pm * 2) * DFF + col], g1 = GF[(size_t)(pm * 2 + 1) * DFF + col];
+        const float w0 = cw[col], w1 = cw[DFF + col], w2 = cw[2 * DFF + col], b = cb[col];
+        const float h0 = pg8::gelu_t(b + w0 * l0 + w1 * l1 + w2 * a0) * g0, h1 = pg8::gelu_t(b + w0 * l1 + w1 * a0 + w2 * a1) * g1;
+        HM[(size_t)(pm * 256) * DFF + col] = (bf16_t)(cvt_pk_bf16(h0, h0) & 0xffffu); HM[(size_t)(pm * 256 + 1) * DFF + col] = (bf16_t)(cvt_pk_bf16(h1, h1) & 0xffffu);
     }
 }
 #ifndef MK_MULTI
 #define MK_MULTI 0
 #endif
-constexpr int PH_PER_LAYER = 8, N_PHASES = 2 + 2 * PH_PER_LAYER;
+constexpr int PH_PER_LAYER = 6, N_PHASES = 2 + 2 * PH_PER_LAYER;
 
 __global__ void __launch_bounds__(NTHR, 2) mega_fwd(Params P) {
     extern __shared__ __attribute__((aligned(16))) unsigned char lds_raw[];
@@ -608,44 +639,44 @@
 #define IN(k) (P.ph_lo <= (k) && (k) < P.ph_hi)
 #define END(k) do { if ((k) + 1 < P.ph_hi) SEAM(); } while (0)
     if (IN(0)) { p0_prologue(P, lds, G); END(0); }
+    float* ssb = (float*)(P.ws + WS_SS);
 #pragma unroll 1
     for (int l = 0; l < 2; ++l) {
         const int pb = 1 + l * PH_PER_LAYER;
         const float* xp = l == 0 ? P.in[I_XP] : X; const float* xs = l == 0 ? P.in[I_XS] : X + (size_t)MP * DMODEL;
-        if (IN(pb + 0)) { norm_rows<true>(xp, xs, P.in[I_N1G] + l * 1024, H, nullptr, G); END(pb + 0); }
-        if (IN(pb + 1)) {
+        if (IN(pb + 0)) {
             pg8::Gemm g{H, (const bf16_t*)(P.ws + WS_WIN) + (size_t)l * DIN * 1024, MT, DIN, 1024}; pg8::StaticOrder S; S.init(MT, DIN, G, (int)blockIdx.x);
             pg8::EpiIn E{(bf16_t*)(P.ws + WS_Q), (bf16_t*)(P.ws + WS_K), (bf16_t*)(P.ws + WS_V), (bf16_t*)(P.ws + WS_U), (bf16_t*)(P.ws + WS_GV),
-                         P.out + O_PK + (size_t)l * 4 * 128 * 128, P.out + O_PV + (size_t)l * 4 * 128 * 128, P.out + O_SK + (size_t)l * 8 * 128 * 128, P.out + O_SV + (size_t)l * 8 * 128 * 128};
+                         P.out + O_PK + (size_t)l * 4 * 128 * 128, P.out + O_PV + (size_t)l * 4 * 128 * 128, P.out + O_SK + (size_t)l * 8 * 128 * 128, P.out + O_SV + (size_t)l * 8 * 128 * 128, ssb + (size_t)(2 * l) * MT};
             pg8::gemm_phase<pg8::EpiIn, pg8::StaticOrder, true, true>(lds, g, S, E);
-            END(pb + 1);
-        }
-        if (IN(pb + 2)) {
+            END(pb + 0);
+        }
+        if (IN(pb + 1)) {
             for (int it = blockIdx.x; it < 784; it += G) {
                 if (it < 520) { const bool smp = it >= 512; attn_item(P, lds, l, smp, smp ? it - 512 : it >> 7, smp ? 0 : it & 127); }
                 else { const bool smp = it >= 776; gmlp_item(P, lds, l, smp, smp ? it - 776 : (it - 520) >> 6, smp ? 0 : (it - 520) & 63); }
             }
+            END(pb + 1);
+        }
+        if (IN(pb + 2)) {
+            pg8::Gemm g{(const bf16_t*)(P.ws + WS_AM), (const bf16_t*)(P.ws + WS_WOUT) + (size_t)l * 1024 * 1024, MT, 1024, 1024}; pg8::StaticOrder S; S.init(MT, 1024, G, (int)blockIdx.x);
+            pg8::EpiRes2 E{xp, xs, X, H, ssb + (size_t)(2 * l + 1) * MT};
+            pg8::gemm_phase<pg8::EpiRes2, pg8::StaticOrder, true, true>(lds, g, S, E);
             END(pb + 2);
         }
         if (IN(pb + 3)) {
-            pg8::Gemm g{(const bf16_t*)(P.ws + WS_AM), (const bf16_t*)(P.ws + WS_WOUT) + (size_t)l * 1024 * 1024, MT, 1024, 1024}; pg8::StaticOrder S; S.init(MT, 1024, G, (int)blockIdx.x);
-            pg8::EpiRes E{xp, xs, X};
-            pg8::gemm_phase<pg8::EpiRes, pg8::StaticOrder, true, true>(lds, g, S, E);
+            pg8::Gemm g{H, (const bf16_t*)(P.ws + WS_WUG) + (size_t)l * 2 * DFF * 1024, MT, 2 * DFF, 1024}; pg8::StaticOrder S; S.init(MT, 2 * DFF, G, (int)blockIdx.x);
+            pg8::EpiUG2 E{(bf16_t*)(P.ws + WS_HM), ssb + (size_t)(2 * l + 1) * MT, P.in[I_CW] + (size_t)l * 3 * DFF, P.in[I_CB] + (size_t)l * DFF, P.in[I_CC] + (size_t)l * 8 * 2 * DFF,
+                          P.out + O_PC + (size_t)l * 4 * 2 * DFF, P.out + O_SC + (size_t)l * 8 * 2 * DFF, (float*)(P.ws + WS_AL), (float*)(P.ws + WS_AF), (float*)(P.ws + WS_GF), lds + 131072};
+            pg8::gemm_phase<pg8::EpiUG2, pg8::StaticOrder, true, true>(lds, g, S, E);
             END(pb + 3);
         }
-        if (IN(pb + 4)) { norm_rows<true>(X, X + (size_t)MP * DMODEL, P.in[I_N2G] + l * 1024, H, nullptr, G); END(pb + 4); }
+        if (IN(pb + 4)) { fix_phase(P, l, G); END(pb + 4); }
         if (IN(pb + 5)) {
-            pg8::Gemm g{H, (const bf16_t*)(P.ws + WS_WUG) + (size_t)l * 2 * DFF * 1024, MT, 2 * DFF, 1024}; pg8::StaticOrder S; S.init(MT, 2 * DFF, G, (int)blockIdx.x);
-            pg8::EpiUG E{(bf16_t*)(P.ws + WS_AU), (bf16_t*)(P.ws + WS_GG), P.out + O_PC + (size_t)l * 4 * 2 * DFF, P.out + O_SC + (size_t)l * 8 * 2 * DFF};
-            pg8::gemm_phase<pg8::EpiUG, pg8::StaticOrder, true, true>(lds, g, S, E);
+            pg8::Gemm g{(const bf16_t*)(P.ws + WS_HM), (const bf16_t*)(P.ws + WS_WDN) + (size_t)l * 1024 * DFF, MT, 1024, DFF}; pg8::StaticOrder S; S.init(MT, 1024, G, (int)blockIdx.x);
+            pg8::EpiRes2 E{X, X + (size_t)MP * DMODEL, X, H, ssb + (size_t)(2 * l + 2) * MT};
+            pg8::gemm_phase<pg8::EpiRes2, pg8::StaticOrder, true, true>(lds, g, S, E);
             END(pb + 5);
-        }
-        if (IN(pb + 6)) { conv_phase(P, l, G); END(pb + 6); }
-        if (IN(pb + 7)) {
-            pg8::Gemm g{(const bf16_t*)(P.ws + WS_GG), (const bf16_t*)(P.ws + WS_WDN) + (size_t)l * 1024 * DFF, MT, 1024, DFF}; pg8::StaticOrder S; S.init(MT, 1024, G, (int)blockIdx.x);
-            pg8::EpiRes E{X, X + (size_t)MP * DMODEL, X};
-            pg8::gemm_phase<pg8::EpiRes, pg8::StaticOrder, true, true>(lds, g, S, E);
-            END(pb + 7);
         }
     }
     if (IN(N_PHASES - 1)) norm_rows<false>(X, X + (size_t)MP * DMODEL, P.in[I_FG], nullptr, X, G);
```

Measured after the change: 2.315 ms. -8.2%, faster.
